# Performance work log

Hardware: AMD Instinct MI355X
Metric: run time of the kernel (lower is better)

The kernel has to match this reference:

```python
"""One inference step of a 4-layer hybrid streaming encoder trunk, run for two request groups that share
the same weights.

Per layer (pre-RMSNorm everywhere, plain residual adds):
  x += 0.5 * SwiGLU_1(norm(x))                                  macaron half-step FFN
  x += W_out [ MLA heads | RWKV-7 heads ](norm(x))               parallel head groups, one input / one output projection
  x += CrossAttn(norm(x), memory K/V)                            4-head attention into 256 memory tokens
  x += 0.5 * SwiGLU_2(norm(x))                                  macaron half-step FFN
final RMSNorm.
All token mixing is chunk-causal with CHUNK = 64 (MLA: block-causal chunk mask; RWKV-7: per-token forward recurrence).

Inputs:
  x_prompt    (BATCH, SEQ, D_MODEL)        first SEQ frames of BATCH new streams, positions 0..SEQ-1
  x_sample    (DEC_BATCH, DEC_SEQ, D_MODEL) next frames of DEC_BATCH running streams, positions PAST_LEN..
  mem_prompt  (BATCH, N_MEM, D_MODEL)      memory tokens of the prompt group
  cache_ckv   (DEPTH, DEC_BATCH, PAST_LEN, KV_RANK)   normalised MLA latents of past frames
  cache_krope (DEPTH, DEC_BATCH, PAST_LEN, DR)        rotated decoupled MLA keys of past frames
  cache_mem_k, cache_mem_v (DEPTH, DEC_BATCH, N_MEM, MEM_HEADS, MEM_HD)  memory keys / values
  state_wkv   (DEPTH, DEC_BATCH, H_B, N_B, N_B)       RWKV-7 matrix state (value x key)
  state_shift (DEPTH, DEC_BATCH, 1, D_SHIFT)          last projected RWKV row (token-shift buffer)
  weights with a leading DEPTH axis, final_norm (D_MODEL,)

Returns (y_prompt, y_sample,
         ckv_prompt (DEPTH, BATCH, SEQ, KV_RANK), krope_prompt (DEPTH, BATCH, SEQ, DR),
         mem_k_prompt, mem_v_prompt (DEPTH, BATCH, N_MEM, MEM_HEADS, MEM_HD),
         wkv_prompt (DEPTH, BATCH, H_B, N_B, N_B), shift_prompt (DEPTH, BATCH, 1, D_SHIFT),
         ckv_sample (DEPTH, DEC_BATCH, DEC_SEQ, KV_RANK), krope_sample (DEPTH, DEC_BATCH, DEC_SEQ, DR),
         wkv_sample (DEPTH, DEC_BATCH, H_B, N_B, N_B), shift_sample (DEPTH, DEC_BATCH, 1, D_SHIFT))
"""
import math
import jax
import jax.numpy as jnp
from jax import lax

D_MODEL = 1024
BATCH = 4
SEQ = 4096
DEPTH = 4
DEC_BATCH = 32
DEC_SEQ = 64
PAST_LEN = 2048

CHUNK = 64
Q_BLOCK = 128
H_A = 8
DN = 64
DR = 32
DV = 64
Q_RANK = 256
KV_RANK = 128
ROPE_THETA = 10000.0
MLA_SCALE = 1.0 / math.sqrt(DN + DR)
H_B = 8
N_B = 64
D_B = H_B * N_B
W_RANK = 64
A_RANK = 64
G_RANK = 128
D_MIX = H_A * DV + D_B
D_SHIFT = 3 * D_B + W_RANK + A_RANK + G_RANK
D_IN = Q_RANK + KV_RANK + DR + D_SHIFT
N_MEM = 256
MEM_HEADS = 4
MEM_HD = D_MODEL // MEM_HEADS
D_FF = 2816
EPS = 1e-6
GN_EPS = 64e-5
NEG_INF = -1e30


def rmsnorm(x, g):
    xf = x.astype(jnp.float32)
    y = xf * lax.rsqrt(jnp.mean(xf * xf, axis=-1, keepdims=True) + EPS)
    return (y * g.astype(jnp.float32)).astype(x.dtype)


def swiglu_half(x, g, w_gate, w_up, w_down):
    h = rmsnorm(x, g)
    return x + 0.5 * ((jax.nn.silu(h @ w_gate) * (h @ w_up)) @ w_down)


def rope(x, pos):
    half = DR // 2
    inv = ROPE_THETA ** (-jnp.arange(half, dtype=jnp.float32) / half)
    ang = pos.astype(jnp.float32)[:, None] * inv[None, :]
    shp = (1, pos.shape[0]) + (1,) * (x.ndim - 3) + (half,)
    cos = jnp.cos(ang).reshape(shp)
    sin = jnp.sin(ang).reshape(shp)
    xf = x.astype(jnp.float32)
    x1, x2 = xf[..., :half], xf[..., half:]
    return jnp.concatenate([x1 * cos - x2 * sin, x1 * sin + x2 * cos], axis=-1).astype(x.dtype)


def mla_block(q_lat, q_rope, q_pos, c_kv, k_rope, k_pos):
    s = (jnp.einsum('bqhc,bkc->bhqk', q_lat, c_kv)
         + jnp.einsum('bqhr,bkr->bhqk', q_rope, k_rope)).astype(jnp.float32) * MLA_SCALE
    limit = (q_pos // CHUNK + 1) * CHUNK
    mask = k_pos[None, :] < limit[:, None]
    s = jnp.where(mask[None, None], s, NEG_INF)
    p = jax.nn.softmax(s, axis=-1).astype(c_kv.dtype)
    return jnp.einsum('bhqk,bkc->bqhc', p, c_kv)


def wkv_scan(r, w, k, v, kk, a, s0):
    def step(S, inp):
        r_t, w_t, k_t, v_t, kk_t, a_t = inp
        sa = jnp.einsum('bhvk,bhk->bhv', S, -kk_t)
        S = (S * w_t[:, :, None, :] + sa[..., None] * (kk_t * a_t)[:, :, None, :]
             + v_t[..., None] * k_t[:, :, None, :])
        return S, jnp.einsum('bhvk,bhk->bhv', S, r_t)
    tm = lambda z: jnp.moveaxis(z, 1, 0)
    S, y = lax.scan(step, s0.astype(jnp.float32), (tm(r), tm(w), tm(k), tm(v), tm(kk), tm(a)))
    return S, jnp.moveaxis(y, 0, 1)


def token_mixer(h, pos, k_pos, ckv_past, krope_past, wkv0, shift0, lp):
    f32 = jnp.float32
    b, t, _ = h.shape
    proj = h @ lp['w_in']
    c_q, c_kv, k_r, p_b = jnp.split(proj, [Q_RANK, Q_RANK + KV_RANK, Q_RANK + KV_RANK + DR], axis=-1)
    q = (rmsnorm(c_q, lp['q_norm']) @ lp['w_uq']).reshape(b, t, H_A, DN + DR)
    q_rope = rope(q[..., DN:], pos)
    q_lat = jnp.einsum('bthd,hcd->bthc', q[..., :DN], lp['w_uk'])
    c_kv = rmsnorm(c_kv, lp['kv_norm'])
    k_r = rope(k_r, pos)
    if ckv_past is None:
        ckv_all, kr_all = c_kv, k_r
    else:
        ckv_all = jnp.concatenate([ckv_past, c_kv], axis=1)
        kr_all = jnp.concatenate([krope_past, k_r], axis=1)
    if t > Q_BLOCK:
        nb = t // Q_BLOCK
        to_blocks = lambda z: jnp.moveaxis(z.reshape((b, nb, Q_BLOCK) + z.shape[2:]), 1, 0)
        o = lax.map(lambda args: mla_block(args[0], args[1], args[2], ckv_all, kr_all, k_pos),
                    (to_blocks(q_lat), to_blocks(q_rope), pos.reshape(nb, Q_BLOCK)))
        o_lat = jnp.moveaxis(o, 0, 1).reshape(b, t, H_A, KV_RANK)
    else:
        o_lat = mla_block(q_lat, q_rope, pos, ckv_all, kr_all, k_pos)
    y_a = jnp.einsum('bthc,hcv->bthv', o_lat, lp['w_uv']).reshape(b, t, H_A * DV)
    prev = jnp.concatenate([shift0, p_b[:, :-1]], axis=1)
    xs = p_b + lp['shift_mu'] * (prev - p_b)
    r, k, v, xw, xa, xg = jnp.split(
        xs, [D_B, 2 * D_B, 3 * D_B, 3 * D_B + W_RANK, 3 * D_B + W_RANK + A_RANK], axis=-1)
    z = (lp['w0'] + jnp.tanh(xw) @ lp['w_up']).astype(f32)
    decay = jnp.exp(-jnp.exp(-jax.nn.softplus(-z) - 0.5))
    a = jax.nn.sigmoid((lp['a0'] + xa @ lp['a_up']).astype(f32))
    g = jax.nn.sigmoid(xg) @ lp['g_up']
    heads = lambda u: u.astype(f32).reshape(b, t, H_B, N_B)
    r_h, k_h, v_h, a_h, w_h = heads(r), heads(k), heads(v), heads(a), heads(decay)
    kk = k_h * lp['k_k'].astype(f32).reshape(H_B, N_B)
    kk = kk * lax.rsqrt(jnp.sum(kk * kk, axis=-1, keepdims=True) + 1e-12)
    k_h = k_h * (1.0 + (a_h - 1.0) * lp['k_a'].astype(f32).reshape(H_B, N_B))
    wkv, y = wkv_scan(r_h, w_h, k_h, v_h, kk, a_h, wkv0)
    mu = jnp.mean(y, axis=-1, keepdims=True)
    var = jnp.mean(jnp.square(y - mu), axis=-1, keepdims=True)
    y = ((y - mu) * lax.rsqrt(var + GN_EPS) * lp['gn_gain'].astype(f32).reshape(H_B, N_B)
         + lp['gn_bias'].astype(f32).reshape(H_B, N_B))
    y = y + jnp.sum(r_h * k_h * lp['r_k'].astype(f32), axis=-1, keepdims=True) * v_h
    y_b = y.reshape(b, t, D_B).astype(h.dtype) * g
    out = jnp.concatenate([y_a, y_b], axis=-1) @ lp['w_out']
    return out, c_kv, k_r, wkv.astype(wkv0.dtype), p_b[:, -1:]


def mem_kv(mem, lp):
    b = mem.shape[0]
    m = rmsnorm(mem, lp['mem_kv_norm'])
    mk = (m @ lp['w_mk']).reshape(b, N_MEM, MEM_HEADS, MEM_HD)
    mv = (m @ lp['w_mv']).reshape(b, N_MEM, MEM_HEADS, MEM_HD)
    return mk, mv


def mem_attend(x, mk, mv, lp):
    b, t, _ = x.shape
    h = rmsnorm(x, lp['xattn_norm'])
    q = (h @ lp['w_mq']).reshape(b, t, MEM_HEADS, MEM_HD)
    s = jnp.einsum('bqhd,bmhd->bhqm', q, mk).astype(jnp.float32) / math.sqrt(MEM_HD)
    p = jax.nn.softmax(s, axis=-1).astype(x.dtype)
    o = jnp.einsum('bhqm,bmhd->bqhd', p, mv).reshape(b, t, D_MODEL)
    return x + o @ lp['w_mo']


def layer(x, pos, k_pos, ckv_past, krope_past, wkv0, shift0, mk, mv, lp):
    x = swiglu_half(x, lp['ffn1_norm'], lp['ffn1_w_gate'], lp['ffn1_w_up'], lp['ffn1_w_down'])
    y, c_kv, k_r, wkv, shift = token_mixer(rmsnorm(x, lp['mix_norm']), pos, k_pos,
                                           ckv_past, krope_past, wkv0, shift0, lp)
    x = x + y
    x = mem_attend(x, mk, mv, lp)
    x = swiglu_half(x, lp['ffn2_norm'], lp['ffn2_w_gate'], lp['ffn2_w_up'], lp['ffn2_w_down'])
    return x, c_kv, k_r, wkv, shift


def setup_inputs(seed: int = 0) -> dict:
    key = jax.random.key(seed)
    keys = jax.random.split(key, 64)
    ctr = [0]

    def nrm(shape, scale):
        kk = keys[ctr[0]]
        ctr[0] += 1
        return scale * jax.random.normal(kk, shape, jnp.float32)

    def gain(shape):
        return 1.0 + nrm(shape, 0.05)

    L, D = DEPTH, D_MODEL
    return {
        'x_prompt': nrm((BATCH, SEQ, D), 1.0),
        'x_sample': nrm((DEC_BATCH, DEC_SEQ, D), 1.0),
        'mem_prompt': nrm((BATCH, N_MEM, D), 1.0),
        'cache_ckv': nrm((L, DEC_BATCH, PAST_LEN, KV_RANK), 1.0),
        'cache_krope': nrm((L, DEC_BATCH, PAST_LEN, DR), 1.0),
        'cache_mem_k': nrm((L, DEC_BATCH, N_MEM, MEM_HEADS, MEM_HD), 1.0),
        'cache_mem_v': nrm((L, DEC_BATCH, N_MEM, MEM_HEADS, MEM_HD), 1.0),
        'state_wkv': nrm((L, DEC_BATCH, H_B, N_B, N_B), 0.5),
        'state_shift': nrm((L, DEC_BATCH, 1, D_SHIFT), 1.0),
        'ffn1_norm': gain((L, D)),
        'ffn1_w_gate': nrm((L, D, D_FF), D ** -0.5),
        'ffn1_w_up': nrm((L, D, D_FF), D ** -0.5),
        'ffn1_w_down': nrm((L, D_FF, D), D_FF ** -0.5),
        'mix_norm': gain((L, D)),
        'w_in': nrm((L, D, D_IN), D ** -0.5),
        'q_norm': gain((L, Q_RANK)),
        'w_uq': nrm((L, Q_RANK, H_A * (DN + DR)), Q_RANK ** -0.5),
        'kv_norm': gain((L, KV_RANK)),
        'w_uk': nrm((L, H_A, KV_RANK, DN), KV_RANK ** -0.5),
        'w_uv': nrm((L, H_A, KV_RANK, DV), KV_RANK ** -0.5),
        'shift_mu': jax.nn.sigmoid(nrm((L, D_SHIFT), 1.0)),
        'w0': -2.0 + nrm((L, D_B), 0.5),
        'w_up': nrm((L, W_RANK, D_B), 0.5 * W_RANK ** -0.5),
        'a0': nrm((L, D_B), 0.5),
        'a_up': nrm((L, A_RANK, D_B), A_RANK ** -0.5),
        'g_up': nrm((L, G_RANK, D_B), G_RANK ** -0.5),
        'k_k': 0.85 + nrm((L, D_B), 0.05),
        'k_a': 1.0 + nrm((L, D_B), 0.05),
        'r_k': nrm((L, H_B, N_B), 0.1),
        'gn_gain': gain((L, D_B)),
        'gn_bias': nrm((L, D_B), 0.02),
        'w_out': nrm((L, D_MIX, D), D_MIX ** -0.5),
        'xattn_norm': gain((L, D)),
        'mem_kv_norm': gain((L, D)),
        'w_mq': nrm((L, D, D), D ** -0.5),
        'w_mk': nrm((L, D, D), D ** -0.5),
        'w_mv': nrm((L, D, D), D ** -0.5),
        'w_mo': nrm((L, D, D), D ** -0.5),
        'ffn2_norm': gain((L, D)),
        'ffn2_w_gate': nrm((L, D, D_FF), D ** -0.5),
        'ffn2_w_up': nrm((L, D, D_FF), D ** -0.5),
        'ffn2_w_down': nrm((L, D_FF, D), D_FF ** -0.5),
        'final_norm': gain((D,)),
    }


def reference(x_prompt, x_sample, mem_prompt, cache_ckv, cache_krope, cache_mem_k, cache_mem_v,
              state_wkv, state_shift, ffn1_norm, ffn1_w_gate, ffn1_w_up, ffn1_w_down, mix_norm, w_in,
              q_norm, w_uq, kv_norm, w_uk, w_uv, shift_mu, w0, w_up, a0, a_up, g_up, k_k, k_a, r_k,
              gn_gain, gn_bias, w_out, xattn_norm, mem_kv_norm, w_mq, w_mk, w_mv, w_mo,
              ffn2_norm, ffn2_w_gate, ffn2_w_up, ffn2_w_down, final_norm):
    b_p = x_prompt.shape[0]
    t_s = x_sample.shape[1]
    pos_p = jnp.arange(x_prompt.shape[1], dtype=jnp.int32)
    pos_s = PAST_LEN + jnp.arange(t_s, dtype=jnp.int32)
    kpos_s = jnp.arange(PAST_LEN + t_s, dtype=jnp.int32)
    wkv_zero = jnp.zeros((b_p, H_B, N_B, N_B), x_prompt.dtype)
    shift_zero = jnp.zeros((b_p, 1, D_SHIFT), x_prompt.dtype)
    xp, xs = x_prompt, x_sample
    ckv_p, kr_p, mk_p, mv_p, wkv_p, sh_p = [], [], [], [], [], []
    ckv_s, kr_s, wkv_s, sh_s = [], [], [], []
    for l in range(DEPTH):
        lp = {
            'ffn1_norm': ffn1_norm[l], 'ffn1_w_gate': ffn1_w_gate[l], 'ffn1_w_up': ffn1_w_up[l],
            'ffn1_w_down': ffn1_w_down[l], 'mix_norm': mix_norm[l], 'w_in': w_in[l],
            'q_norm': q_norm[l], 'w_uq': w_uq[l], 'kv_norm': kv_norm[l], 'w_uk': w_uk[l],
            'w_uv': w_uv[l], 'shift_mu': shift_mu[l], 'w0': w0[l], 'w_up': w_up[l], 'a0': a0[l],
            'a_up': a_up[l], 'g_up': g_up[l], 'k_k': k_k[l], 'k_a': k_a[l], 'r_k': r_k[l],
            'gn_gain': gn_gain[l], 'gn_bias': gn_bias[l], 'w_out': w_out[l],
            'xattn_norm': xattn_norm[l], 'mem_kv_norm': mem_kv_norm[l], 'w_mq': w_mq[l],
            'w_mk': w_mk[l], 'w_mv': w_mv[l], 'w_mo': w_mo[l], 'ffn2_norm': ffn2_norm[l],
            'ffn2_w_gate': ffn2_w_gate[l], 'ffn2_w_up': ffn2_w_up[l], 'ffn2_w_down': ffn2_w_down[l],
        }
        mk, mv = mem_kv(mem_prompt, lp)
        xp, c1, k1, s1, h1 = layer(xp, pos_p, pos_p, None, None, wkv_zero, shift_zero, mk, mv, lp)
        ckv_p.append(c1); kr_p.append(k1); mk_p.append(mk); mv_p.append(mv)
        wkv_p.append(s1); sh_p.append(h1)
        xs, c2, k2, s2, h2 = layer(xs, pos_s, kpos_s, cache_ckv[l], cache_krope[l], state_wkv[l],
                                   state_shift[l], cache_mem_k[l], cache_mem_v[l], lp)
        ckv_s.append(c2); kr_s.append(k2); wkv_s.append(s2); sh_s.append(h2)
    y_prompt = rmsnorm(xp, final_norm)
    y_sample = rmsnorm(xs, final_norm)
    return (y_prompt, y_sample,
            jnp.stack(ckv_p), jnp.stack(kr_p), jnp.stack(mk_p), jnp.stack(mv_p),
            jnp.stack(wkv_p), jnp.stack(sh_p),
            jnp.stack(ckv_s), jnp.stack(kr_s), jnp.stack(wkv_s), jnp.stack(sh_s))
```

## Files before the change

### kernel.hip

```cpp
#include <hip/hip_runtime.h>
#include <hip/hip_cooperative_groups.h>
#include <stdint.h>
#include <stdio.h>
namespace cg = cooperative_groups;

typedef unsigned short u16;
using bf16x8 = __attribute__((ext_vector_type(8))) short;
using f32x4 = __attribute__((ext_vector_type(4))) float;
using f32x16 = __attribute__((ext_vector_type(16))) float;

#ifndef REP_WHICH
#define REP_WHICH 0
#endif
#ifndef N_LAUNCH_PER_PHASE
#define N_LAUNCH_PER_PHASE 0
#endif

constexpr int TP = 16384, TS = 2048, T = TP + TS, NL = 4;
constexpr int DFF = 2816, DIN = 2208, DINP = 2304, DSH = 1792;
constexpr int NTHR = 512;
constexpr int SMEM_BYTES = 139264 + 2048;
constexpr int SMEM_ITEM = 139264 + 1024;
constexpr float QSCALE = 0.10206207261596577f * 1.4426950408889634f;
constexpr float XSCALE = 0.0625f * 1.4426950408889634f;

constexpr size_t OO_Y = 0;
constexpr size_t OO_CKVP = OO_Y + (size_t)T * 1024;
constexpr size_t OO_KRP = OO_CKVP + (size_t)NL * 4 * 4096 * 128;
constexpr size_t OO_MKP = OO_KRP + (size_t)NL * 4 * 4096 * 32;
constexpr size_t OO_MVP = OO_MKP + (size_t)NL * 4 * 256 * 1024;
constexpr size_t OO_WKVP = OO_MVP + (size_t)NL * 4 * 256 * 1024;
constexpr size_t OO_SHP = OO_WKVP + (size_t)NL * 4 * 8 * 4096;
constexpr size_t OO_CKVS = OO_SHP + (size_t)NL * 4 * DSH;
constexpr size_t OO_KRS = OO_CKVS + (size_t)NL * 32 * 64 * 128;
constexpr size_t OO_WKVS = OO_KRS + (size_t)NL * 32 * 64 * 32;
constexpr size_t OO_SHS = OO_WKVS + (size_t)NL * 32 * 8 * 4096;
constexpr size_t OO_END = OO_SHS + (size_t)NL * 32 * DSH;

constexpr size_t al256(size_t x) { return (x + 255) & ~(size_t)255; }
constexpr size_t W_X = 0;
constexpr size_t W_XB = W_X + al256((size_t)T * 1024 * 4);
constexpr size_t W_SSQ = W_XB + al256((size_t)T * 1024 * 2);
constexpr size_t W_ACT = W_SSQ + al256((size_t)T * 4 * 4);
constexpr size_t W_WB = W_ACT;
constexpr size_t W_BB = W_WB + al256((size_t)T * 512 * 4);
constexpr size_t W_GB = W_BB + al256((size_t)T * 512 * 4);
constexpr size_t W_QX = W_ACT;
constexpr size_t W_PROJ = W_ACT + al256((size_t)T * DFF * 2);
constexpr size_t W_AO = W_PROJ;
constexpr size_t W_CQB = W_PROJ + al256((size_t)T * DINP * 2);
constexpr size_t W_A2 = W_CQB + al256((size_t)T * 256 * 2);
constexpr size_t W_QB = W_A2 + al256((size_t)T * 256 * 2);
constexpr size_t W_XO = W_QB;
constexpr size_t W_RB = W_QB + al256((size_t)T * 1280 * 2);
constexpr size_t W_KB = W_RB + al256((size_t)T * 512 * 4);
constexpr size_t W_VB = W_KB + al256((size_t)T * 512 * 4);
constexpr size_t W_KKB = W_VB + al256((size_t)T * 512 * 4);
constexpr size_t W_KP = W_KKB + al256((size_t)T * 512 * 4);
constexpr size_t W_KS = W_KP + al256((size_t)4 * 4096 * 160 * 2);
constexpr size_t W_VTP = W_KS + al256((size_t)32 * 2112 * 160 * 2);
constexpr size_t W_VTS = W_VTP + al256((size_t)4 * 128 * 4096 * 2);
constexpr size_t W_MKP = W_VTS + al256((size_t)32 * 128 * 2112 * 2);
constexpr size_t W_MVTP = W_MKP + al256((size_t)NL * 16 * 65536 * 2);
constexpr size_t W_MKS = W_MVTP + al256((size_t)NL * 16 * 65536 * 2);
constexpr size_t W_MVTS = W_MKS + al256((size_t)128 * 65536 * 2);
constexpr size_t W_MB = W_MVTS + al256((size_t)128 * 65536 * 2);
constexpr size_t W_ROPE = W_MB + al256((size_t)1024 * 1024 * 2);
constexpr size_t W_CNT = W_ROPE + al256((size_t)4096 * 16 * 8);
constexpr size_t W_YB = W_CNT + 32768;
constexpr size_t W_CQ = W_YB + al256((size_t)T * 512 * 4);
constexpr size_t W_WT = W_CQ + al256((size_t)2304 * 4096 * 4);
constexpr size_t W_CRR = W_PROJ + al256((size_t)T * 1536 * 2);
constexpr size_t W_CPT = W_CQB;
static_assert(W_CRR + (size_t)2304 * 4096 * 2 <= W_CQB, "RRt must fit behind AO");
static_assert((size_t)2304 * 4096 * 2 <= 2 * al256((size_t)T * 256 * 2), "Pt must fit in CQB+A2");
constexpr size_t WE_GU1 = 0;
constexpr size_t WE_D1 = WE_GU1 + (size_t)5632 * 1024;
constexpr size_t WE_IN = WE_D1 + (size_t)1024 * DFF;
constexpr size_t WE_Q = WE_IN + (size_t)DINP * 1024;
constexpr size_t WE_RW = WE_Q + (size_t)1280 * 256;
constexpr size_t WE_OUT = WE_RW + (size_t)1536 * 256;
constexpr size_t WE_MQ = WE_OUT + (size_t)1024 * 1536;
constexpr size_t WE_MK = WE_MQ + (size_t)1024 * 1024;
constexpr size_t WE_MV = WE_MK + (size_t)1024 * 1024;
constexpr size_t WE_MO = WE_MV + (size_t)1024 * 1024;
constexpr size_t WE_GU2 = WE_MO + (size_t)1024 * 1024;
constexpr size_t WE_D2 = WE_GU2 + (size_t)5632 * 1024;
constexpr size_t WE_LAYER = WE_D2 + (size_t)1024 * DFF;
constexpr size_t W_END = W_WT + al256(WE_LAYER * NL * 2);

enum { I_XP = 0, I_XS, I_MEMP, I_CCKV, I_CKR, I_CMK, I_CMV, I_SWKV, I_SSH, I_F1N, I_F1G, I_F1U, I_F1D, I_MIXN, I_WIN,
       I_QN, I_WUQ, I_KVN, I_WUK, I_WUV, I_MU, I_W0, I_WUP, I_A0, I_AUP, I_GUP, I_KK, I_KA, I_RK, I_GNG, I_GNB, I_WOUT,
       I_XN, I_MKVN, I_WMQ, I_WMK, I_WMV, I_WMO, I_F2N, I_F2G, I_F2U, I_F2D, I_FN, N_IN };

struct Params {
  const float* in[N_IN];
  float* out;
  char* ws;
  int ph_lo, ph_hi;
};

typedef const __attribute__((address_space(4))) Params& KPR;

typedef __bf16 bf2_t __attribute__((ext_vector_type(2)));
typedef float f2_t __attribute__((ext_vector_type(2)));
__device__ __forceinline__ u16 f2bf(float f) { __bf16 b = (__bf16)f; return __builtin_bit_cast(u16, b); }
__device__ __forceinline__ float bf2f(u16 h) { return __uint_as_float(((unsigned)h) << 16); }
__device__ __forceinline__ unsigned pack2(float a, float b) { f2_t v = {a, b}; bf2_t r = __builtin_convertvector(v, bf2_t); return __builtin_bit_cast(unsigned, r); }
__device__ __forceinline__ float wave_sum(float x) {
#pragma unroll
  for (int o = 32; o; o >>= 1) x += __shfl_xor(x, o);
  return x;
}
__device__ __forceinline__ float dpp_sum8(float x) {
  x += __int_as_float(__builtin_amdgcn_update_dpp(0, __float_as_int(x), 0xB1, 0xF, 0xF, false));
  x += __int_as_float(__builtin_amdgcn_update_dpp(0, __float_as_int(x), 0x4E, 0xF, 0xF, false));
  x += __int_as_float(__builtin_amdgcn_update_dpp(0, __float_as_int(x), 0x141, 0xF, 0xF, false));
  return x;
}
__device__ __forceinline__ int tidx() { int t = threadIdx.x; asm volatile("" : "+v"(t)); return t; }
__device__ __forceinline__ float fma_s(float a, float b, float c) { float d; asm("v_fma_f32 %0, %1, %2, %3" : "=v"(d) : "v"(a), "v"(b), "v"(c)); return d; }
__device__ __forceinline__ float sub_s(float a, float b) { float d; asm("v_sub_f32 %0, %1, %2" : "=v"(d) : "v"(a), "v"(b)); return d; }
__device__ __forceinline__ float add_s(float a, float b) { float d; asm("v_add_f32 %0, %1, %2" : "=v"(d) : "v"(a), "v"(b)); return d; }
__device__ __forceinline__ float mul_s(float a, float b) { float d; asm("v_mul_f32 %0, %1, %2" : "=v"(d) : "v"(a), "v"(b)); return d; }
__device__ __forceinline__ float sigmoidf_(float x) { return 1.f / (1.f + __expf(-x)); }

constexpr int BM = 256, BK = 64, HALF = 128, HT = HALF * BK;

__device__ __forceinline__ int lds_byte(int r, int c) {
  int st = (r >> 4) * 2 + (c >> 5), rr = r & 15, cc = c & 31, ob = rr * 64 + cc * 2;
  return st * 1024 + (ob ^ (((ob >> 9) & 1) << 5));
}
__device__ __forceinline__ void stage_rc(int b, int& R, int& C) {
  int st = b / 1024, sb = b % 1024, swz = sb ^ (((sb >> 9) & 1) << 5);
  R = (st >> 1) * 16 + swz / 64; C = (st & 1) * 32 + (swz % 64) / 2;
}

__device__ __forceinline__ void tile_map(int tile, int nM, int nN, int& pm, int& pn) {
  const int ntiles = nM * nN;
  int wgid = tile;
  { int q = ntiles / 8, r = ntiles % 8, xcd = wgid % 8, off = wgid / 8;
    wgid = (xcd < r ? xcd * (q + 1) : r * (q + 1) + (xcd - r) * q) + off; }
  int nig = 8 * nN, gid = wgid / nig, fm = gid * 8, gsz = min(nM - fm, 8);
  pm = fm + ((wgid % nig) % gsz); pn = (wgid % nig) / gsz;
}

template <class Epi>
__device__ __forceinline__ void gemm_tile(const u16* __restrict__ A, const u16* __restrict__ Bt, const int K,
                                          const int pm, const int pn, Epi epi) {
  extern __shared__ __attribute__((aligned(16))) char smem[];
  u16* shm = (u16*)smem;
#define SA(b, h) (shm + ((b) * 2 + (h)) * HT)
#define SB(b, h) (shm + (4 + (b) * 2 + (h)) * HT)
#define STAGE(P, BASE, br, kt) do { const u16* _gb = BASE + ((long)(br) * K + (long)(kt) * BK); \
    __builtin_amdgcn_global_load_lds((const unsigned*)((const char*)_gb + so0), \
        (__attribute__((address_space(3))) unsigned*)((char*)(P) + wu16), 16, 0, 0); \
    __builtin_amdgcn_global_load_lds((const unsigned*)((const char*)_gb + so1), \
        (__attribute__((address_space(3))) unsigned*)((char*)(P) + wu16 + 8192), 16, 0, 0); } while (0)
#define LDA(dst, b, h) for (int m = 0; m < 4; ++m) for (int k = 0; k < 2; ++k) \
    dst[m][k] = *reinterpret_cast<const bf16x8*>((char*)SA(b, h) + lds_byte(wr * 64 + m * 16 + fr, k * 32 + fq * 8))
#define LDB(dst, b, h) for (int n = 0; n < 2; ++n) for (int k = 0; k < 2; ++k) \
    dst[n][k] = *reinterpret_cast<const bf16x8*>((char*)SB(b, h) + lds_byte(wc * 32 + n * 16 + fr, k * 32 + fq * 8))
#define MMA(ai, bj, At_, Bt_) do { __builtin_amdgcn_s_setprio(1); \
    for (int m = 0; m < 4; ++m) for (int n = 0; n < 2; ++n) for (int k = 0; k < 2; ++k) \
      acc[ai][bj][m][n] = __builtin_amdgcn_mfma_f32_16x16x32_bf16(At_[m][k], Bt_[n][k], acc[ai][bj][m][n], 0, 0, 0); \
    __builtin_amdgcn_s_setprio(0); } while (0)
#define WAIT_V(n) asm volatile("s_waitcnt vmcnt(" #n ")" ::: "memory")
#define WAIT_L(n) asm volatile("s_waitcnt lgkmcnt(" #n ")" ::: "memory")
#define BAR __builtin_amdgcn_s_barrier()
#define SCHED __builtin_amdgcn_sched_barrier(0)
  const int tid_ = tidx();
  const int wid = tid_ >> 6, lane = tid_ & 63, wr = wid >> 2, wc = wid & 3, fr = lane & 15, fq = lane >> 4;
  const int nt = K / BK;
  const int wu16 = __builtin_amdgcn_readfirstlane(tid_ >> 6) * 1024;
  {
    unsigned so0, so1;
    { int _r, _c; stage_rc(tid_ * 16, _r, _c); so0 = (unsigned)(_r * K + _c) * 2u;
      stage_rc(tid_ * 16 + 8192, _r, _c); so1 = (unsigned)(_r * K + _c) * 2u; }
    const int brow = pm * BM, bcol = pn * BM;
    f32x4 acc[2][2][4][2] = {};
    bf16x8 At[4][2], B0[2][2], B1[2][2];
    STAGE(SB(0, 0), Bt, bcol, 0); STAGE(SA(0, 0), A, brow, 0);
    STAGE(SB(0, 1), Bt, bcol + HALF, 0); STAGE(SA(0, 1), A, brow + HALF, 0);
    if (wr == 1) BAR;
    WAIT_V(4); BAR;
    STAGE(SB(1, 0), Bt, bcol, 1); STAGE(SA(1, 0), A, brow, 1); STAGE(SB(1, 1), Bt, bcol + HALF, 1);
    WAIT_V(6); BAR;
    for (int t = 0; t < nt - 2; t += 2) {
      LDB(B0, 0, 0); SCHED; LDA(At, 0, 0); STAGE(SA(1, 1), A, brow + HALF, t + 1);
      WAIT_L(8); BAR; WAIT_L(0); MMA(0, 0, At, B0); BAR; SCHED;
      LDB(B1, 0, 1); STAGE(SB(0, 0), Bt, bcol, t + 2);
      BAR; WAIT_L(0); MMA(0, 1, At, B1); BAR;
      LDA(At, 0, 1); STAGE(SA(0, 0), A, brow, t + 2);
      BAR; WAIT_L(0); MMA(1, 0, At, B0); BAR; SCHED;
      STAGE(SB(0, 1), Bt, bcol + HALF, t + 2);
      WAIT_V(6); BAR; MMA(1, 1, At, B1); BAR;
      LDB(B0, 1, 0); SCHED; LDA(At, 1, 0); STAGE(SA(0, 1), A, brow + HALF, t + 2);
      WAIT_L(8); BAR; WAIT_L(0); MMA(0, 0, At, B0); BAR; SCHED;
      LDB(B1, 1, 1); STAGE(SB(1, 0), Bt, bcol, t + 3);
      BAR; WAIT_L(0); MMA(0, 1, At, B1); BAR;
      LDA(At, 1, 1); STAGE(SA(1, 0), A, brow, t + 3);
      BAR; WAIT_L(0); MMA(1, 0, At, B0); BAR; SCHED;
      STAGE(SB(1, 1), Bt, bcol + HALF, t + 3);
      WAIT_V(6); BAR; MMA(1, 1, At, B1); BAR;
    }
    { LDB(B0, 0, 0); LDA(At, 0, 0); STAGE(SA(1, 1), A, brow + HALF, nt - 1);
      BAR; WAIT_L(0); MMA(0, 0, At, B0); BAR;
      LDB(B1, 0, 1); BAR; WAIT_L(0); MMA(0, 1, At, B1); BAR;
      LDA(At, 0, 1); WAIT_V(4); BAR; WAIT_L(0); MMA(1, 0, At, B0); MMA(1, 1, At, B1); BAR; }
    { LDB(B0, 1, 0); LDA(At, 1, 0); WAIT_V(2); BAR; WAIT_L(0); MMA(0, 0, At, B0); BAR;
      LDB(B1, 1, 1); WAIT_V(0); BAR; WAIT_L(0); MMA(0, 1, At, B1); BAR;
      LDA(At, 1, 1); BAR; WAIT_L(0); MMA(1, 0, At, B0); MMA(1, 1, At, B1); BAR; }
    if (wr == 0) BAR;
    float* stg = (float*)smem;
    int tx = tid_;
    asm volatile("" : "+v"(tx));
    const int ewr = tx >> 8, ewc = (tx >> 6) & 3, efr = tx & 15, efq = (tx >> 4) & 3;
#define EPI_HALF(ai) do { \
    __syncthreads(); \
    _Pragma("unroll") for (int bj = 0; bj < 2; ++bj) _Pragma("unroll") for (int m = 0; m < 4; ++m) \
    _Pragma("unroll") for (int n = 0; n < 2; ++n) _Pragma("unroll") for (int j = 0; j < 4; ++j) \
      stg[(ewr * 64 + m * 16 + efq * 4 + j) * 260 + bj * HALF + ewc * 32 + n * 16 + efr] = acc[ai][bj][m][n][j]; \
    __syncthreads(); \
    for (int i = 0; i < 8; ++i) { \
      int item = i * NTHR + tx; int rl = item >> 5, qp = item & 31; \
      int cl = (qp >> 2) * 32 + (qp & 3) * 4; \
      float4 v0 = *(const float4*)(stg + rl * 260 + cl), v1 = *(const float4*)(stg + rl * 260 + cl + 16); \
      int row = brow + ai * HALF + rl; \
      float ss = epi.apply4(row, bcol + cl, v0, v1); \
      if (Epi::kSsq) { \
        ss += __shfl_xor(ss, 1); ss += __shfl_xor(ss, 2); ss += __shfl_xor(ss, 4); ss += __shfl_xor(ss, 8); ss += __shfl_xor(ss, 16); \
        if (qp == 0) epi.ssq_out(row, pn, ss); \
      } \
    } } while (0)
    EPI_HALF(0);
    EPI_HALF(1);
#undef EPI_HALF
    __syncthreads();
  }
#undef SA
#undef SB
#undef STAGE
#undef LDA
#undef LDB
#undef MMA
}

template <class Epi>
__device__ __forceinline__ void gemm_phase(const u16* __restrict__ A, const u16* __restrict__ Bt, const int K,
                                           const int nM, const int nN, const int rot, Epi epi) {
  const int G = gridDim.x;
  for (int tile = (int)((blockIdx.x + G - (rot % G)) % G); tile < nM * nN; tile += G) {
    int pm, pn; tile_map(tile, nM, nN, pm, pn);
    gemm_tile(A, Bt, K, pm, pn, epi);
  }
}

__device__ __forceinline__ float rstd_from_ssq(const float* ssq, int row) {
  float4 s = *(const float4*)(ssq + (size_t)row * 4);
  return rsqrtf((s.x + s.y + s.z + s.w) * (1.f / 1024.f) + 1e-6f);
}
__device__ __forceinline__ uint2 pack4(float4 v) { uint2 w; w.x = pack2(v.x, v.y); w.y = pack2(v.z, v.w); return w; }
__device__ __forceinline__ float silu_mul(float g, float u) { return g / (1.f + __expf(-g)) * u; }
struct EpiGU {
  static constexpr bool kSsq = false;
  const float* ssq; u16* act;
  __device__ __forceinline__ float apply4(int row, int c0, float4 g, float4 u) const {
    float rs = rstd_from_ssq(ssq, row);
    float4 o = make_float4(silu_mul(g.x * rs, u.x * rs), silu_mul(g.y * rs, u.y * rs), silu_mul(g.z * rs, u.z * rs), silu_mul(g.w * rs, u.w * rs));
    *(uint2*)(act + (size_t)row * DFF + ((c0 & ~31) >> 1) + (c0 & 15)) = pack4(o);
    return 0.f;
  }
  __device__ __forceinline__ void ssq_out(int, int, float) const {}
};
struct EpiRes {
  static constexpr bool kSsq = true;
  float* x; u16* xb; float* ssq; float coef;
  __device__ __forceinline__ float apply4(int row, int c0, float4 v0, float4 v1) const {
    size_t i = (size_t)row * 1024 + c0;
    float4 a = *(const float4*)(x + i), b = *(const float4*)(x + i + 16);
    a.x += coef * v0.x; a.y += coef * v0.y; a.z += coef * v0.z; a.w += coef * v0.w;
    b.x += coef * v1.x; b.y += coef * v1.y; b.z += coef * v1.z; b.w += coef * v1.w;
    *(float4*)(x + i) = a; *(float4*)(x + i + 16) = b;
    *(uint2*)(xb + i) = pack4(a); *(uint2*)(xb + i + 16) = pack4(b);
    return a.x * a.x + a.y * a.y + a.z * a.z + a.w * a.w + b.x * b.x + b.y * b.y + b.z * b.z + b.w * b.w;
  }
  __device__ __forceinline__ void ssq_out(int row, int pn, float v) const { ssq[(size_t)row * 4 + pn] = v; }
};
struct EpiScaleBf {
  static constexpr bool kSsq = false;
  const float* ssq; u16* o; int ld;
  __device__ __forceinline__ float apply4(int row, int c0, float4 v0, float4 v1) const {
    float rs = rstd_from_ssq(ssq, row);
    size_t i = (size_t)row * ld + c0;
    *(uint2*)(o + i) = pack4(make_float4(v0.x * rs, v0.y * rs, v0.z * rs, v0.w * rs));
    *(uint2*)(o + i + 16) = pack4(make_float4(v1.x * rs, v1.y * rs, v1.z * rs, v1.w * rs));
    return 0.f;
  }
  __device__ __forceinline__ void ssq_out(int, int, float) const {}
};
struct EpiQ {
  static constexpr bool kSsq = false;
  u16* qb; const float2* rope;
  __device__ __forceinline__ float apply4(int row, int c0, float4 v0, float4 v1) const {
    if (c0 < 1024) {
      size_t i = (size_t)row * 1280 + (c0 >> 7) * 160 + (c0 & 127);
      *(uint2*)(qb + i) = pack4(v0); *(uint2*)(qb + i + 16) = pack4(v1);
    } else {
      int h = (c0 - 1024) >> 5, f0 = c0 & 15;
      int pos = row < TP ? (row & 4095) : (2048 + ((row - TP) & 63));
      const float2* cs = rope + pos * 16 + f0;
      float2 c_0 = cs[0], c_1 = cs[1], c_2 = cs[2], c_3 = cs[3];
      size_t i = (size_t)row * 1280 + h * 160 + 128 + f0;
      *(uint2*)(qb + i) = pack4(make_float4(v0.x * c_0.x - v1.x * c_0.y, v0.y * c_1.x - v1.y * c_1.y, v0.z * c_2.x - v1.z * c_2.y, v0.w * c_3.x - v1.w * c_3.y));
      *(uint2*)(qb + i + 16) = pack4(make_float4(v0.x * c_0.y + v1.x * c_0.x, v0.y * c_1.y + v1.y * c_1.x, v0.z * c_2.y + v1.z * c_2.x, v0.w * c_3.y + v1.w * c_3.x));
    }
    return 0.f;
  }
  __device__ __forceinline__ void ssq_out(int, int, float) const {}
};
__device__ __forceinline__ float decay_f(float z) {
  float nz = -z;
  float sp = fmaxf(nz, 0.f) + __logf(1.f + __expf(-fabsf(nz)));
  return __expf(-__expf(-sp - 0.5f));
}
struct EpiRW {
  static constexpr bool kSsq = false;
  const float* w0; const float* a0; const float* ka; char* ws;
  __device__ __forceinline__ void acol(size_t i, int c, float4 v) const {
    float* bb = (float*)(ws + W_BB); float* kb = (float*)(ws + W_KB); const float* kkb = (const float*)(ws + W_KKB);
    float4 a_0 = *(const float4*)(a0 + c), k_a = *(const float4*)(ka + c), kk = *(const float4*)(kkb + i), k = *(const float4*)(kb + i);
    float4 a = make_float4(sigmoidf_(a_0.x + v.x), sigmoidf_(a_0.y + v.y), sigmoidf_(a_0.z + v.z), sigmoidf_(a_0.w + v.w));
    *(float4*)(bb + i) = make_float4(kk.x * a.x, kk.y * a.y, kk.z * a.z, kk.w * a.w);
    *(float4*)(kb + i) = make_float4(k.x * (1.f + (a.x - 1.f) * k_a.x), k.y * (1.f + (a.y - 1.f) * k_a.y), k.z * (1.f + (a.z - 1.f) * k_a.z), k.w * (1.f + (a.w - 1.f) * k_a.w));
  }
  __device__ __forceinline__ float apply4(int row, int c0, float4 v0, float4 v1) const {
    if (c0 < 512) {
      float* wb = (float*)(ws + W_WB);
      float4 z0 = *(const float4*)(w0 + c0), z1 = *(const float4*)(w0 + c0 + 16);
      size_t i = (size_t)row * 512 + c0;
      *(float4*)(wb + i) = make_float4(decay_f(z0.x + v0.x), decay_f(z0.y + v0.y), decay_f(z0.z + v0.z), decay_f(z0.w + v0.w));
      *(float4*)(wb + i + 16) = make_float4(decay_f(z1.x + v1.x), decay_f(z1.y + v1.y), decay_f(z1.z + v1.z), decay_f(z1.w + v1.w));
    } else if (c0 < 1024) {
      int c = c0 - 512; size_t i = (size_t)row * 512 + c;
      acol(i, c, v0); acol(i + 16, c + 16, v1);
    } else {
      u16* gb = (u16*)(ws + W_GB);
      size_t i = (size_t)row * 512 + (c0 - 1024);
      *(uint2*)(gb + i) = pack4(v0); *(uint2*)(gb + i + 16) = pack4(v1);
    }
    return 0.f;
  }
  __device__ __forceinline__ void ssq_out(int, int, float) const {}
};
template <bool ISV>
struct EpiMem {
  static constexpr bool kSsq = false;
  float* of; u16* ob;
  __device__ __forceinline__ void quad(int row, int col, float4 v) const {
    *(float4*)(of + (size_t)row * 1024 + col) = v;
    int b = row >> 8, m = row & 255, h = col >> 8, d = col & 255;
    if (ISV) {
      u16* o = ob + (size_t)((b * 4 + h) * 256 + d) * 256 + m;
      o[0] = f2bf(v.x); o[256] = f2bf(v.y); o[512] = f2bf(v.z); o[768] = f2bf(v.w);
    } else {
      *(uint2*)(ob + (size_t)((b * 4 + h) * 256 + m) * 256 + d) = pack4(v);
    }
  }
  __device__ __forceinline__ float apply4(int row, int c0, float4 v0, float4 v1) const {
    quad(row, c0, v0); quad(row, c0 + 16, v1);
    return 0.f;
  }
  __device__ __forceinline__ void ssq_out(int, int, float) const {}
};

template <class F>
__device__ __forceinline__ void tconv(u16* dst, int ldd, int N, int K, int rot, F f) {
  extern __shared__ __attribute__((aligned(16))) char smem[];
  float* t = (float*)smem;
  const int nk = K / 64, nt = (N / 64) * nk, G = gridDim.x;
  const int tid = tidx(), a = tid >> 6, c = tid & 63;
  for (int tile = (int)((blockIdx.x + G - (rot % G)) % G); tile < nt; tile += G) {
    int n0 = (tile / nk) * 64, k0 = (tile % nk) * 64;
    __syncthreads();
#pragma unroll
    for (int i = 0; i < 8; ++i) { int kk = a + 8 * i; t[kk * 65 + c] = f(k0 + kk, n0 + c); }
    __syncthreads();
#pragma unroll
    for (int i = 0; i < 8; ++i) { int nn = a + 8 * i; dst[(size_t)(n0 + nn) * ldd + k0 + c] = f2bf(t[c * 65 + nn]); }
  }
}

template <class F>
__device__ __forceinline__ void tconv_v(u16* dst, int ldd, int N, int K, int vb, int nvb, F f) {
  extern __shared__ __attribute__((aligned(16))) char smem[];
  float* t = (float*)smem;
  const int nk = K / 64, nt = (N / 64) * nk;
  const int tid = tidx(), a = tid >> 6, c = tid & 63;
  for (int tile = vb; tile < nt; tile += nvb) {
    int n0 = (tile / nk) * 64, k0 = (tile % nk) * 64;
    __syncthreads();
#pragma unroll
    for (int i = 0; i < 8; ++i) { int kk = a + 8 * i; t[kk * 65 + c] = f(k0 + kk, n0 + c); }
    __syncthreads();
#pragma unroll
    for (int i = 0; i < 8; ++i) { int nn = a + 8 * i; dst[(size_t)(n0 + nn) * ldd + k0 + c] = f2bf(t[c * 65 + nn]); }
  }
  __syncthreads();
}

template <int DK, int DV, int RPG>
__device__ __forceinline__ void attn_item(const u16* __restrict__ Qb, int ldq, int nrows, const u16* __restrict__ Kb, int ldk,
                                          const u16* __restrict__ Vtb, int ldvt, int nkeys, u16* __restrict__ Ob, int ldo) {
  extern __shared__ __attribute__((aligned(16))) char smem[];
  constexpr int KS = DK + 8, VS = 68;
  u16* sK = (u16*)smem;
  u16* sV = sK + 64 * KS;
  const int tid = tidx(), wid = tid >> 6, lane = tid & 63, q = lane & 31, hh = lane >> 5;
  const int row = wid * 32 + q;
  const bool active = (wid * 32) < nrows;
  bf16x8 qf[DK / 16];
  if (active) {
#pragma unroll
    for (int ks = 0; ks < DK / 16; ++ks) qf[ks] = *(const bf16x8*)(Qb + (size_t)row * ldq + ks * 16 + hh * 8);
  }
  f32x16 o[DV / 32];
#pragma unroll
  for (int dt = 0; dt < DV / 32; ++dt)
#pragma unroll
    for (int i = 0; i < 16; ++i) o[dt][i] = 0.f;
  float mrun = -1e30f, lrun = 0.f;
  const int nkt = nkeys >> 6;
  constexpr int KCH = (64 * (DK / 8) + NTHR - 1) / NTHR;
  static_assert(DV == 128 && KCH <= 4, "staging registers are written out by hand");
  uint4 kr0, kr1, kr2, kr3, vr0, vr1;
#define AT_KL(N_, kt_) { const int c = tid + N_ * NTHR; if (N_ < KCH && c < 64 * (DK / 8)) { const int r = c / (DK / 8), cc = c % (DK / 8); \
      kr##N_ = *(const uint4*)(Kb + (size_t)((kt_) * 64 + r) * ldk + cc * 8); } }
#define AT_VL(N_, kt_) { const int c = tid + N_ * NTHR; const int r = c >> 3, cc = c & 7; vr##N_ = *(const uint4*)(Vtb + (size_t)r * ldvt + (kt_) * 64 + cc * 8); }
#define AT_GLOAD(kt_) do { AT_KL(0, kt_) AT_KL(1, kt_) AT_KL(2, kt_) AT_KL(3, kt_) AT_VL(0, kt_) AT_VL(1, kt_) } while (0)
#define AT_KS(N_) { const int c = tid + N_ * NTHR; if (N_ < KCH && c < 64 * (DK / 8)) { const int r = c / (DK / 8), cc = c % (DK / 8); *(uint4*)(sK + r * KS + cc * 8) = kr##N_; } }
#define AT_VS(N_) { const int c = tid + N_ * NTHR; const int r = c >> 3, cc = c & 7; uint2* d = (uint2*)(sV + r * VS + cc * 8); \
      const uint4 t_ = vr##N_; d[0] = make_uint2(t_.x, t_.y); d[1] = make_uint2(t_.z, t_.w); }
  AT_GLOAD(0);
  for (int kt = 0; kt < nkt; ++kt) {
    __syncthreads();
    AT_KS(0) AT_KS(1) AT_KS(2) AT_KS(3) AT_VS(0) AT_VS(1)
    __syncthreads();
    if (kt + 1 < nkt) AT_GLOAD(kt + 1);
    if (active) {
      f32x16 s0, s1;
#pragma unroll
      for (int i = 0; i < 16; ++i) { s0[i] = 0.f; s1[i] = 0.f; }
#pragma unroll
      for (int ks = 0; ks < DK / 16; ++ks) {
        bf16x8 a0 = *(const bf16x8*)(sK + q * KS + ks * 16 + hh * 8);
        bf16x8 a1 = *(const bf16x8*)(sK + (32 + q) * KS + ks * 16 + hh * 8);
        s0 = __builtin_amdgcn_mfma_f32_32x32x16_bf16(a0, qf[ks], s0, 0, 0, 0);
        s1 = __builtin_amdgcn_mfma_f32_32x32x16_bf16(a1, qf[ks], s1, 0, 0, 0);
      }
      float mx = s0[0];
#pragma unroll
      for (int i = 1; i < 16; ++i) mx = fmaxf(mx, s0[i]);
#pragma unroll
      for (int i = 0; i < 16; ++i) mx = fmaxf(mx, s1[i]);
      mx = fmaxf(mx, __shfl_xor(mx, 32));
      float mn = fmaxf(mrun, mx);
      float alpha = __builtin_amdgcn_exp2f(mrun - mn);
      mrun = mn;
      float ps = 0.f;
#pragma unroll
      for (int i = 0; i < 16; ++i) { s0[i] = __builtin_amdgcn_exp2f(sub_s(s0[i], mn)); ps = add_s(ps, s0[i]); }
#pragma unroll
      for (int i = 0; i < 16; ++i) { s1[i] = __builtin_amdgcn_exp2f(sub_s(s1[i], mn)); ps = add_s(ps, s1[i]); }
      lrun = lrun * alpha + ps;
#pragma unroll
      for (int dt = 0; dt < DV / 32; ++dt)
#pragma unroll
        for (int i = 0; i < 16; ++i) o[dt][i] = mul_s(o[dt][i], alpha);
#pragma unroll
      for (int kb = 0; kb < 2; ++kb)
#pragma unroll
        for (int s = 0; s < 2; ++s) {
          union { bf16x8 v; unsigned u[4]; } pf;
#pragma unroll
          for (int jj = 0; jj < 4; ++jj) {
            float e0 = kb ? s1[8 * s + 2 * jj] : s0[8 * s + 2 * jj];
            float e1 = kb ? s1[8 * s + 2 * jj + 1] : s0[8 * s + 2 * jj + 1];
            pf.u[jj] = pack2(e0, e1);
          }
          const int kbase = kb * 32 + s * 16 + 4 * hh;
#pragma unroll
          for (int dt = 0; dt < DV / 32; ++dt) {
            const u16* vp = sV + (dt * 32 + q) * VS + kbase;
            union { bf16x8 v; uint2 u[2]; } vf;
            vf.u[0] = *(const uint2*)vp; vf.u[1] = *(const uint2*)(vp + 8);
            o[dt] = __builtin_amdgcn_mfma_f32_32x32x16_bf16(vf.v, pf.v, o[dt], 0, 0, 0);
          }
        }
    }
  }
  if (active) {
    lrun += __shfl_xor(lrun, 32);
    float inv = 1.f / lrun;
    u16* op = Ob + (size_t)(row / RPG) * ldo + (size_t)(row % RPG) * DV;
#pragma unroll
    for (int dt = 0; dt < DV / 32; ++dt)
#pragma unroll
      for (int g = 0; g < 4; ++g) {
        uint2 w;
        w.x = pack2(o[dt][4 * g] * inv, o[dt][4 * g + 1] * inv);
        w.y = pack2(o[dt][4 * g + 2] * inv, o[dt][4 * g + 3] * inv);
        *(uint2*)(op + dt * 32 + 8 * g + 4 * hh) = w;
      }
  }
}

#undef AT_GLOAD
#undef AT_KL
#undef AT_VL
#undef AT_KS
#undef AT_VS
__device__ __forceinline__ float dpp_sum16(float x) {
  x += __int_as_float(__builtin_amdgcn_update_dpp(0, __float_as_int(x), 0xB1, 0xF, 0xF, false));
  x += __int_as_float(__builtin_amdgcn_update_dpp(0, __float_as_int(x), 0x4E, 0xF, 0xF, false));
  x += __int_as_float(__builtin_amdgcn_update_dpp(0, __float_as_int(x), 0x141, 0xF, 0xF, false));
  x += __int_as_float(__builtin_amdgcn_update_dpp(0, __float_as_int(x), 0x140, 0xF, 0xF, false));
  return x;
}
__device__ __forceinline__ void scan_item(KPR p, int l, int g0, int h, int half, int nsteps, const float* S0, float* Sout) {
  extern __shared__ __attribute__((aligned(16))) char smem[];
  float* sT = (float*)smem;
  float* sV = sT + 5 * 4096;
  const float* src0 = (const float*)(p.ws + W_RB) + h * 64; const float* src1 = (const float*)(p.ws + W_WB) + h * 64;
  const float* src2 = (const float*)(p.ws + W_KB) + h * 64; const float* src3 = (const float*)(p.ws + W_KKB) + h * 64;
  const float* src4 = (const float*)(p.ws + W_BB) + h * 64;
  const float* VB = (const float*)(p.ws + W_VB) + h * 64 + half * 32;
  float* YB = (float*)(p.ws + W_YB) + h * 64 + half * 32;
  const int tid = tidx();
  const int il = tid >> 4, sub = tid & 15, j0 = sub * 4, i = half * 32 + il;
  float s[4];
#pragma unroll
  for (int j = 0; j < 4; ++j) s[j] = S0 ? S0[i * 64 + j0 + j] : 0.f;
  float4 pa0, pa1, pa2, pa3, pa4, pb0, pb1, pb2, pb3, pb4, pfv;
  const int e0 = tid, e1 = tid + NTHR;
  const int st0 = e0 >> 4, c40 = (e0 & 15) * 4, st1 = e1 >> 4, c41 = (e1 & 15) * 4;
  const int stv = tid >> 3, c4v = (tid & 7) * 4;
#define SC_GL1(x, c0_) pa##x = *(const float4*)(src##x + (size_t)(g0 + (c0_) + st0) * 512 + c40); \
                       pb##x = *(const float4*)(src##x + (size_t)(g0 + (c0_) + st1) * 512 + c41);
#define SC_GLOAD(c0_) do { SC_GL1(0, c0_) SC_GL1(1, c0_) SC_GL1(2, c0_) SC_GL1(3, c0_) SC_GL1(4, c0_) \
    pfv = *(const float4*)(VB + (size_t)(g0 + (c0_) + stv) * 512 + c4v); } while (0)
#define SC_ST1(x) *(float4*)(sT + x * 4096 + st0 * 64 + c40) = pa##x; *(float4*)(sT + x * 4096 + st1 * 64 + c41) = pb##x;
  SC_GLOAD(0);
  for (int c0 = 0; c0 < nsteps; c0 += 64) {
    __syncthreads();
    SC_ST1(0) SC_ST1(1) SC_ST1(2) SC_ST1(3) SC_ST1(4)
    *(float4*)(sV + stv * 32 + c4v) = pfv;
    __syncthreads();
    if (c0 + 64 < nsteps) SC_GLOAD(c0 + 64);
#define SC_LD(S, st_) do { const int _s = (st_) < 64 ? (st_) : 63; \
      S##r = *(const float4*)(sT + _s * 64 + j0); S##w = *(const float4*)(sT + 4096 + _s * 64 + j0); \
      S##k = *(const float4*)(sT + 8192 + _s * 64 + j0); S##q = *(const float4*)(sT + 12288 + _s * 64 + j0); \
      S##b = *(const float4*)(sT + 16384 + _s * 64 + j0); S##v = sV[_s * 32 + il]; } while (0)
#define SC_STEP(S, st_) do { \
      float sa = -dpp_sum16(fma_s(s[1], S##q.y, mul_s(s[0], S##q.x)) + fma_s(s[3], S##q.w, mul_s(s[2], S##q.z))); \
      s[0] = fma_s(sa, S##b.x, fma_s(s[0], S##w.x, mul_s(S##v, S##k.x))); \
      s[1] = fma_s(sa, S##b.y, fma_s(s[1], S##w.y, mul_s(S##v, S##k.y))); \
      s[2] = fma_s(sa, S##b.z, fma_s(s[2], S##w.z, mul_s(S##v, S##k.z))); \
      s[3] = fma_s(sa, S##b.w, fma_s(s[3], S##w.w, mul_s(S##v, S##k.w))); \
      float y = dpp_sum16(fma_s(s[1], S##r.y, mul_s(s[0], S##r.x)) + fma_s(s[3], S##r.w, mul_s(s[2], S##r.z))); \
      ykeep = (sub == ((st_) & 15)) ? y : ykeep; } while (0)
    float4 Ar, Aw, Ak, Aq, Ab, Br, Bw, Bk, Bq, Bb, Cr, Cw, Ck, Cq, Cb, Dr, Dw, Dk, Dq, Db;
    float Av, Bv, Cv, Dv, ykeep = 0.f;
    SC_LD(A, 0); SC_LD(B, 1); SC_LD(C, 2);
    for (int st = 0; st < 64; st += 4) {
      SC_LD(D, st + 3); SC_STEP(A, st);
      SC_LD(A, st + 4); SC_STEP(B, st + 1);
      SC_LD(B, st + 5); SC_STEP(C, st + 2);
      SC_LD(C, st + 6); SC_STEP(D, st + 3);
      if ((st & 15) == 12) YB[(size_t)(g0 + c0 + (st - 12) + sub) * 512 + il] = ykeep;
    }
  }
#undef SC_LD
#undef SC_STEP
#undef SC_GLOAD
#undef SC_GL1
#undef SC_ST1
  *(float4*)(Sout + i * 64 + j0) = make_float4(s[0], s[1], s[2], s[3]);
}

constexpr int LS = 68;
constexpr int LBUF = 64 * LS;
constexpr int LH = 72;

__device__ __forceinline__ void split8(const float* x, bf16x8& hi, bf16x8& lo) {
  union { bf16x8 v; unsigned u[4]; } H, Lo;
#pragma unroll
  for (int j = 0; j < 4; ++j) {
    const unsigned h = pack2(x[2 * j], x[2 * j + 1]);
    H.u[j] = h;
    Lo.u[j] = pack2(x[2 * j] - __uint_as_float(h << 16), x[2 * j + 1] - __uint_as_float(h & 0xffff0000u));
  }
  hi = H.v; lo = Lo.v;
}
template <int AM, int AK, int BKS, int BN>
__device__ __forceinline__ void mm64(const float* A, const float* B, f32x4 (&acc)[2], int m0, int n0, int lane) {
  const int lr = lane & 15, lq = lane >> 4;
#pragma unroll
  for (int ks = 0; ks < 2; ++ks) {
    const int k0 = ks * 32 + lq * 8;
    float a[8];
    if (AK == 1) {
      float4 x0 = *(const float4*)(A + (m0 + lr) * AM + k0), x1 = *(const float4*)(A + (m0 + lr) * AM + k0 + 4);
      a[0] = x0.x; a[1] = x0.y; a[2] = x0.z; a[3] = x0.w; a[4] = x1.x; a[5] = x1.y; a[6] = x1.z; a[7] = x1.w;
    } else {
#pragma unroll
      for (int j = 0; j < 8; ++j) a[j] = A[(m0 + lr) * AM + (k0 + j) * AK];
    }
    bf16x8 ah, al; split8(a, ah, al);
#pragma unroll
    for (int nt = 0; nt < 2; ++nt) {
      const int n = n0 + nt * 16 + lr;
      float b[8];
      if (BKS == 1) {
        float4 x0 = *(const float4*)(B + n * BN + k0), x1 = *(const float4*)(B + n * BN + k0 + 4);
        b[0] = x0.x; b[1] = x0.y; b[2] = x0.z; b[3] = x0.w; b[4] = x1.x; b[5] = x1.y; b[6] = x1.z; b[7] = x1.w;
      } else {
#pragma unroll
        for (int j = 0; j < 8; ++j) b[j] = B[(k0 + j) * BKS + n * BN];
      }
      bf16x8 bh, bl; split8(b, bh, bl);
      acc[nt] = __builtin_amdgcn_mfma_f32_16x16x32_bf16(ah, bh, acc[nt], 0, 0, 0);
      acc[nt] = __builtin_amdgcn_mfma_f32_16x16x32_bf16(ah, bl, acc[nt], 0, 0, 0);
      acc[nt] = __builtin_amdgcn_mfma_f32_16x16x32_bf16(al, bh, acc[nt], 0, 0, 0);
    }
  }
}
#define MM_ZERO(acc) do { acc[0] = f32x4{0.f, 0.f, 0.f, 0.f}; acc[1] = f32x4{0.f, 0.f, 0.f, 0.f}; } while (0)
#define MM_FOREACH(acc, BODY) do { _Pragma("unroll") for (int nt_ = 0; nt_ < 2; ++nt_) _Pragma("unroll") for (int rg_ = 0; rg_ < 4; ++rg_) { \
    const int m = m0 + lq * 4 + rg_, n = n0 + nt_ * 16 + lr; const float val = acc[nt_][rg_]; BODY } } while (0)

__device__ __forceinline__ void cprep_item(KPR p, int grow0, int h, int cid) {
  extern __shared__ __attribute__((aligned(16))) char smem[];
  float* B0 = (float*)smem; float* B1 = B0 + LBUF; float* B2 = B1 + LBUF; float* B3 = B2 + LBUF;
  float* B4 = B3 + LBUF; float* B5 = B4 + LBUF; float* B6 = B5 + LBUF; float* B7 = B6 + LBUF;
  float* wC = (float*)(smem + 139264);
  const int tid = tidx(), wid = tid >> 6, lane = tid & 63, lr = lane & 15, lq = lane >> 4;
  const int m0 = (wid >> 1) * 16, n0 = (wid & 1) * 32;
  const float* WB = (const float*)(p.ws + W_WB) + h * 64; const float* KKB = (const float*)(p.ws + W_KKB) + h * 64;
  const float* BB = (const float*)(p.ws + W_BB) + h * 64; const float* KB = (const float*)(p.ws + W_KB) + h * 64;
  const float* RB = (const float*)(p.ws + W_RB) + h * 64; const float* VB = (const float*)(p.ws + W_VB) + h * 64;
  f32x4 acc[2];
  __syncthreads();
#pragma unroll
  for (int q = 0; q < 2; ++q) {
    const int e = tid + q * NTHR, t = e >> 4, c4 = (e & 15) * 4;
    const size_t gi = (size_t)(grow0 + t) * 512 + c4;
    *(float4*)(B0 + t * LS + c4) = *(const float4*)(WB + gi);
    float4 kk = *(const float4*)(KKB + gi);
    *(float4*)(B1 + t * LS + c4) = make_float4(-kk.x, -kk.y, -kk.z, -kk.w);
    *(float4*)(B2 + t * LS + c4) = *(const float4*)(BB + gi);
    *(float4*)(B3 + t * LS + c4) = *(const float4*)(KB + gi);
    *(float4*)(B4 + t * LS + c4) = *(const float4*)(RB + gi);
  }
  __syncthreads();
  {
    const int j = tid & 63, sg = tid >> 6;
    float wv[8];
#pragma unroll
    for (int u = 0; u < 8; ++u) wv[u] = B0[(sg * 8 + u) * LS + j];
#pragma unroll
    for (int u = 1; u < 8; ++u) wv[u] *= wv[u - 1];
    float* segp = B5;
    segp[sg * 64 + j] = wv[7];
    __syncthreads();
    float pre = 1.f;
    for (int u = 0; u < sg; ++u) pre *= segp[u * 64 + j];
#pragma unroll
    for (int u = 0; u < 8; ++u) B0[(sg * 8 + u) * LS + j] = wv[u] * pre;
    if (sg == 7) wC[j] = wv[7] * pre;
  }
  __syncthreads();
  for (int e = tid; e < 4096; e += NTHR) {
    const int t = e >> 6, j = e & 63, o = t * LS + j;
    const float wt = B0[o], wp = t ? B0[o - LS] : 1.f, iw = 1.f / wt;
    B1[o] *= wp; B2[o] *= iw; B3[o] *= iw; B4[o] *= wt;
  }
  __syncthreads();
  MM_ZERO(acc); mm64<LS, 1, 1, LS>(B2, B1, acc, m0, n0, lane);
  MM_FOREACH(acc, { const float v = m < n ? val : 0.f; B5[m * LS + n] = v; B6[m * LS + n] = v + (m == n ? 1.f : 0.f); });
  __syncthreads();
  MM_ZERO(acc); mm64<LS, 1, LS, 1>(B5, B5, acc, m0, n0, lane);
  MM_FOREACH(acc, { B7[m * LS + n] = val; });
  __syncthreads();
  for (int it = 0; it < 5; ++it) {
    MM_ZERO(acc); mm64<LS, 1, LS, 1>(B6, B7, acc, m0, n0, lane);
    f32x4 acc2[2]; MM_ZERO(acc2);
    if (it < 4) mm64<LS, 1, LS, 1>(B7, B7, acc2, m0, n0, lane);
    __syncthreads();
    MM_FOREACH(acc, { B6[m * LS + n] += val; });
    if (it < 4) MM_FOREACH(acc2, { B7[m * LS + n] = val; });
    __syncthreads();
  }
  MM_ZERO(acc); mm64<1, LS, LS, 1>(B1, B6, acc, m0, n0, lane);
  MM_FOREACH(acc, { B5[m * LS + n] = val; });
  MM_ZERO(acc); mm64<LS, 1, 1, LS>(B3, B1, acc, m0, n0, lane);
  MM_FOREACH(acc, { B0[m * LS + n] = m < n ? val : 0.f; });
  __syncthreads();
  MM_ZERO(acc); mm64<LS, 1, LS, 1>(B0, B6, acc, m0, n0, lane);
  MM_FOREACH(acc, { B7[m * LS + n] = val; });
  __syncthreads();
  MM_ZERO(acc); mm64<LS, 1, 1, LS>(B2, B4, acc, m0, n0, lane);
  {
    f32x4 acc2[2]; MM_ZERO(acc2); mm64<LS, 1, 1, LS>(B3, B4, acc2, m0, n0, lane);
    __syncthreads();
    MM_FOREACH(acc, { B0[m * LS + n] = m <= n ? val : 0.f; });
    MM_FOREACH(acc2, { B1[m * LS + n] = m <= n ? val : 0.f; });
  }
  __syncthreads();
  {
    u16* RRT = (u16*)(p.ws + W_CRR) + (size_t)cid * 4096;
    MM_ZERO(acc); mm64<1, LS, 1, LS>(B0, B5, acc, m0, n0, lane);
    MM_FOREACH(acc, { RRT[m * 64 + n] = f2bf(val + B4[m * LS + n]); });
    MM_ZERO(acc); mm64<LS, 1, LS, 1>(B7, B0, acc, m0, n0, lane);
    MM_FOREACH(acc, { B6[m * LS + n] = val + B1[m * LS + n]; });
  }
  __syncthreads();
  for (int e = tid; e < 4096; e += NTHR) {
    const int t = e >> 6, j = e & 63, o = t * LS + j;
    const float wc = wC[j];
    B2[o] *= wc; B3[o] *= wc;
  }
#pragma unroll
  for (int q = 0; q < 2; ++q) {
    const int e = tid + q * NTHR, t = e >> 4, c4 = (e & 15) * 4;
    *(float4*)(B4 + t * LS + c4) = *(const float4*)(VB + (size_t)(grow0 + t) * 512 + c4);
  }
  __syncthreads();
  {
    float* YB = (float*)(p.ws + W_YB) + h * 64;
    MM_ZERO(acc); mm64<1, LS, LS, 1>(B6, B4, acc, m0, n0, lane);
    MM_FOREACH(acc, { YB[(size_t)(grow0 + m) * 512 + n] = val; });
    u16* PT = (u16*)(p.ws + W_CPT) + (size_t)cid * 4096;
    MM_ZERO(acc); mm64<1, LS, 1, LS>(B2, B5, acc, m0, n0, lane);
    MM_FOREACH(acc, { PT[m * 64 + n] = f2bf(val + (m == n ? wC[m] : 0.f)); });
    MM_ZERO(acc); mm64<LS, 1, LS, 1>(B7, B2, acc, m0, n0, lane);
    MM_FOREACH(acc, { B0[m * LS + n] = val + B3[m * LS + n]; });
  }
  __syncthreads();
  {
    float* CQ = (float*)(p.ws + W_CQ) + (size_t)cid * 4096;
    MM_ZERO(acc); mm64<1, LS, LS, 1>(B4, B0, acc, m0, n0, lane);
    MM_FOREACH(acc, { CQ[m * 64 + n] = val; });
  }
}

__device__ __forceinline__ void phase_cprep(KPR p) {
  for (int id = blockIdx.x; id < 2304; id += gridDim.x) {
    if (id < 2048) { int b = id >> 9, h = (id >> 6) & 7, c = id & 63; cprep_item(p, b * 4096 + c * 64, h, id); }
    else { int k = id - 2048; cprep_item(p, TP + (k >> 3) * 64, k & 7, id); }
  }
}

__device__ __forceinline__ void cseq_item(KPR p, int g0, int h, int nch, int cid0, const float* S0, float* Sout) {
  extern __shared__ __attribute__((aligned(16))) char smem[];
  float* Sf = (float*)smem;
  float* Qf = Sf + LBUF;
  float* Yf = Qf + LBUF;
  u16* Rb = (u16*)(Yf + LBUF);
  u16* Pb = Rb + 64 * LH;
  const int tid = tidx(), wid = tid >> 6, lane = tid & 63, lr = lane & 15, lq = lane >> 4;
  const int m0 = (wid >> 1) * 16, n0 = (wid & 1) * 32;
  float* YB = (float*)(p.ws + W_YB) + h * 64;
  const u16* RRT = (const u16*)(p.ws + W_CRR) + (size_t)cid0 * 4096;
  const u16* PT = (const u16*)(p.ws + W_CPT) + (size_t)cid0 * 4096;
  const float* CQ = (const float*)(p.ws + W_CQ) + (size_t)cid0 * 4096;
  __syncthreads();
  for (int e = tid; e < 4096; e += NTHR) { const int i = e >> 6, j = e & 63; Sf[i * LS + j] = S0 ? S0[e] : 0.f; }
  const int hr = tid >> 3, hc = (tid & 7) * 8;
  const int f0t = tid >> 4, f0c = (tid & 15) * 4;
  uint4 pr, pp; float4 q0, q1, y0, y1;
#define CS_LOAD(c_) do { \
    pr = *(const uint4*)(RRT + (size_t)(c_) * 4096 + hr * 64 + hc); pp = *(const uint4*)(PT + (size_t)(c_) * 4096 + hr * 64 + hc); \
    q0 = *(const float4*)(CQ + (size_t)(c_) * 4096 + f0t * 64 + f0c); q1 = *(const float4*)(CQ + (size_t)(c_) * 4096 + (f0t + 32) * 64 + f0c); \
    y0 = *(const float4*)(YB + (size_t)(g0 + (c_) * 64 + f0t) * 512 + f0c); y1 = *(const float4*)(YB + (size_t)(g0 + (c_) * 64 + f0t + 32) * 512 + f0c); } while (0)
  CS_LOAD(0);
  for (int c = 0; c < nch; ++c) {
    __syncthreads();
    *(uint4*)(Rb + hr * LH + hc) = pr; *(uint4*)(Pb + hr * LH + hc) = pp;
    *(float4*)(Qf + f0t * LS + f0c) = q0; *(float4*)(Qf + (f0t + 32) * LS + f0c) = q1;
    *(float4*)(Yf + f0t * LS + f0c) = y0; *(float4*)(Yf + (f0t + 32) * LS + f0c) = y1;
    __syncthreads();
    if (c + 1 < nch) CS_LOAD(c + 1);
    f32x4 ay[2], as[2]; MM_ZERO(ay); MM_ZERO(as);
#pragma unroll
    for (int ks = 0; ks < 2; ++ks) {
      const int k0 = ks * 32 + lq * 8;
      const bf16x8 ra = *(const bf16x8*)(Rb + (m0 + lr) * LH + k0);
      float sa[8];
      { float4 x0 = *(const float4*)(Sf + (m0 + lr) * LS + k0), x1 = *(const float4*)(Sf + (m0 + lr) * LS + k0 + 4);
        sa[0] = x0.x; sa[1] = x0.y; sa[2] = x0.z; sa[3] = x0.w; sa[4] = x1.x; sa[5] = x1.y; sa[6] = x1.z; sa[7] = x1.w; }
      bf16x8 sah, sal; split8(sa, sah, sal);
#pragma unroll
      for (int nt = 0; nt < 2; ++nt) {
        const int n = n0 + nt * 16 + lr;
        float sb[8];
        { float4 x0 = *(const float4*)(Sf + n * LS + k0), x1 = *(const float4*)(Sf + n * LS + k0 + 4);
          sb[0] = x0.x; sb[1] = x0.y; sb[2] = x0.z; sb[3] = x0.w; sb[4] = x1.x; sb[5] = x1.y; sb[6] = x1.z; sb[7] = x1.w; }
        bf16x8 sbh, sbl; split8(sb, sbh, sbl);
        ay[nt] = __builtin_amdgcn_mfma_f32_16x16x32_bf16(ra, sbh, ay[nt], 0, 0, 0);
        ay[nt] = __builtin_amdgcn_mfma_f32_16x16x32_bf16(ra, sbl, ay[nt], 0, 0, 0);
        const bf16x8 pb = *(const bf16x8*)(Pb + n * LH + k0);
        as[nt] = __builtin_amdgcn_mfma_f32_16x16x32_bf16(sah, pb, as[nt], 0, 0, 0);
        as[nt] = __builtin_amdgcn_mfma_f32_16x16x32_bf16(sal, pb, as[nt], 0, 0, 0);
      }
    }
    MM_FOREACH(ay, { YB[(size_t)(g0 + c * 64 + m) * 512 + n] = val + Yf[m * LS + n]; });
    __syncthreads();
    MM_FOREACH(as, { Sf[m * LS + n] = val + Qf[m * LS + n]; });
  }
#undef CS_LOAD
  __syncthreads();
  for (int e = tid; e < 4096; e += NTHR) { const int i = e >> 6, j = e & 63; Sout[e] = Sf[i * LS + j]; }
}

__device__ __forceinline__ void phase_yfin(KPR p, int l) {
  const int tid = tidx(), wid = tid >> 6, lane = tid & 63;
  const float* YB = (const float*)(p.ws + W_YB); const float* RB = (const float*)(p.ws + W_RB); const float* KB = (const float*)(p.ws + W_KB);
  const float* VB = (const float*)(p.ws + W_VB); const u16* GB = (const u16*)(p.ws + W_GB); u16* AO = (u16*)(p.ws + W_AO);
  const float* rk = p.in[I_RK] + l * 512; const float* gng = p.in[I_GNG] + l * 512; const float* gnb = p.in[I_GNB] + l * 512;
  for (int g = blockIdx.x * 8 + wid; g < T; g += gridDim.x * 8) {
#pragma unroll 2
    for (int h = 0; h < 8; ++h) {
      size_t i = (size_t)g * 512 + h * 64 + lane;
      float y = YB[i];
      float mu = wave_sum(y) * (1.f / 64.f);
      float dlt = y - mu;
      float var = wave_sum(dlt * dlt) * (1.f / 64.f);
      float bon = wave_sum(RB[i] * KB[i] * rk[h * 64 + lane]);
      float v = dlt * rsqrtf(var + 64e-5f) * gng[h * 64 + lane] + gnb[h * 64 + lane] + bon * VB[i];
      AO[(size_t)g * 1536 + 1024 + h * 64 + lane] = f2bf(v * bf2f(GB[i]));
    }
  }
}

__device__ __forceinline__ void phase_init(KPR p) {
  const int G = gridDim.x, tid = tidx(), wid = tid >> 6, lane = tid & 63;
  const int gw = blockIdx.x * 8 + wid, nw = G * 8;
  if (blockIdx.x == 0) for (int i = tid; i < 8192; i += NTHR) ((int*)(p.ws + W_CNT))[i] = 0;
  {
    float* X = (float*)(p.ws + W_X); u16* XB = (u16*)(p.ws + W_XB); float* SSQ = (float*)(p.ws + W_SSQ);
    for (int g = gw; g < T; g += nw) {
      const float* src = g < TP ? p.in[I_XP] + (size_t)g * 1024 : p.in[I_XS] + (size_t)(g - TP) * 1024;
      float ss = 0.f;
#pragma unroll
      for (int i = 0; i < 4; ++i) {
        float4 v = *(const float4*)(src + i * 256 + lane * 4);
        *(float4*)(X + (size_t)g * 1024 + i * 256 + lane * 4) = v;
        uint2 w; w.x = pack2(v.x, v.y); w.y = pack2(v.z, v.w);
        *(uint2*)(XB + (size_t)g * 1024 + i * 256 + lane * 4) = w;
        ss += v.x * v.x + v.y * v.y + v.z * v.z + v.w * v.w;
      }
      ss = wave_sum(ss);
      if (lane == 0) *(float4*)(SSQ + (size_t)g * 4) = make_float4(ss, 0.f, 0.f, 0.f);
    }
  }
  {
    u16* MB = (u16*)(p.ws + W_MB);
    for (int g = gw; g < 1024; g += nw) {
      const float* src = p.in[I_MEMP] + (size_t)g * 1024;
      float4 v[4]; float ss = 0.f;
#pragma unroll
      for (int i = 0; i < 4; ++i) { v[i] = *(const float4*)(src + i * 256 + lane * 4); ss += v[i].x * v[i].x + v[i].y * v[i].y + v[i].z * v[i].z + v[i].w * v[i].w; }
      ss = wave_sum(ss);
      float rs = rsqrtf(ss * (1.f / 1024.f) + 1e-6f);
#pragma unroll
      for (int i = 0; i < 4; ++i) {
        uint2 w; w.x = pack2(v[i].x * rs, v[i].y * rs); w.y = pack2(v[i].z * rs, v[i].w * rs);
        *(uint2*)(MB + (size_t)g * 1024 + i * 256 + lane * 4) = w;
      }
    }
  }
  {
    float2* RT = (float2*)(p.ws + W_ROPE);
    for (int e = blockIdx.x * NTHR + tid; e < 4096 * 16; e += G * NTHR) {
      int pos = e >> 4, i = e & 15;
      float inv = powf(10000.f, -(float)i / 16.f);
      float ang = (float)pos * inv;
      float sn, cs; sincosf(ang, &sn, &cs);
      RT[e] = make_float2(cs, sn);
    }
  }
  int rot = 0;
  for (int l = 0; l < NL; ++l) {
    u16* WT = (u16*)(p.ws + W_WT) + (size_t)l * WE_LAYER;
    for (int f = 0; f < 2; ++f) {
      const float* nrm = p.in[f ? I_F2N : I_F1N] + l * 1024;
      const float* wg = p.in[f ? I_F2G : I_F1G] + (size_t)l * 1024 * DFF;
      const float* wu = p.in[f ? I_F2U : I_F1U] + (size_t)l * 1024 * DFF;
      const float* wd = p.in[f ? I_F2D : I_F1D] + (size_t)l * 1024 * DFF;
      tconv(WT + (f ? WE_GU2 : WE_GU1), 1024, 5632, 1024, rot, [=](int k, int n) {
        int j = (n >> 5) * 16 + (n & 15);
        const float* s = ((n >> 4) & 1) ? wu : wg;
        return nrm[k] * s[(size_t)k * DFF + j];
      });
      rot += 88 * 16;
      tconv(WT + (f ? WE_D2 : WE_D1), DFF, 1024, DFF, rot, [=](int k, int n) { return wd[(size_t)k * 1024 + n]; });
      rot += 16 * 44;
    }
    {
      const float* nrm = p.in[I_MIXN] + l * 1024; const float* w = p.in[I_WIN] + (size_t)l * 1024 * DIN;
      tconv(WT + WE_IN, 1024, DINP, 1024, rot, [=](int k, int n) { return n < DIN ? nrm[k] * w[(size_t)k * DIN + n] : 0.f; });
      rot += 36 * 16;
    }
    {
      const float* nrm = p.in[I_QN] + l * 256; const float* wuq = p.in[I_WUQ] + (size_t)l * 256 * 768;
      const float* wuk = p.in[I_WUK] + (size_t)l * 8 * 128 * 64;
      tconv(WT + WE_Q, 256, 1280, 256, rot, [=](int k, int n) {
        float r;
        if (n < 1024) {
          int h = n >> 7, c = n & 127;
          const float* a = wuq + (size_t)k * 768 + h * 96; const float* b = wuk + (size_t)(h * 128 + c) * 64;
          r = 0.f;
          for (int d = 0; d < 64; ++d) r += a[d] * b[d];
        } else {
          int hr = n - 1024;
          r = wuq[(size_t)k * 768 + (hr >> 5) * 96 + 64 + (hr & 31)];
        }
        return r * nrm[k] * QSCALE;
      });
      rot += 20 * 4;
    }
    {
      const float* wup = p.in[I_WUP] + (size_t)l * 64 * 512; const float* aup = p.in[I_AUP] + (size_t)l * 64 * 512;
      const float* gup = p.in[I_GUP] + (size_t)l * 128 * 512;
      tconv(WT + WE_RW, 256, 1536, 256, rot, [=](int k, int n) {
        if (n < 512) return k < 64 ? wup[k * 512 + n] : 0.f;
        if (n < 1024) return (k >= 64 && k < 128) ? aup[(k - 64) * 512 + n - 512] : 0.f;
        return k >= 128 ? gup[(k - 128) * 512 + n - 1024] : 0.f;
      });
      rot += 24 * 4;
    }
    {
      const float* wuv = p.in[I_WUV] + (size_t)l * 8 * 128 * 64; const float* wo = p.in[I_WOUT] + (size_t)l * 1024 * 1024;
      tconv(WT + WE_OUT, 1536, 1024, 1536, rot, [=](int k, int n) {
        if (k < 1024) {
          int h = k >> 7, c = k & 127;
          const float* a = wuv + (size_t)(h * 128 + c) * 64; const float* b = wo + (size_t)(h * 64) * 1024 + n;
          float r = 0.f;
          for (int v = 0; v < 64; ++v) r += a[v] * b[(size_t)v * 1024];
          return r;
        }
        return wo[(size_t)(512 + k - 1024) * 1024 + n];
      });
      rot += 16 * 24;
    }
    {
      const float* nx = p.in[I_XN] + l * 1024; const float* nm = p.in[I_MKVN] + l * 1024;
      const float* wq = p.in[I_WMQ] + (size_t)l * 1048576; const float* wk = p.in[I_WMK] + (size_t)l * 1048576;
      const float* wv = p.in[I_WMV] + (size_t)l * 1048576; const float* wo = p.in[I_WMO] + (size_t)l * 1048576;
      tconv(WT + WE_MQ, 1024, 1024, 1024, rot, [=](int k, int n) { return nx[k] * wq[(size_t)k * 1024 + n] * XSCALE; });
      tconv(WT + WE_MK, 1024, 1024, 1024, rot, [=](int k, int n) { return nm[k] * wk[(size_t)k * 1024 + n]; });
      tconv(WT + WE_MV, 1024, 1024, 1024, rot, [=](int k, int n) { return nm[k] * wv[(size_t)k * 1024 + n]; });
      tconv(WT + WE_MO, 1024, 1024, 1024, rot, [=](int k, int n) { return wo[(size_t)k * 1024 + n]; });
    }
  }
}

__device__ __forceinline__ void phase_prep(KPR p, int l) {
  const int G = gridDim.x, tid = tidx(), wid = tid >> 6, lane = tid & 63;
  const int gw = blockIdx.x * 8 + wid, nw = G * 8;
  const u16* PROJ = (const u16*)(p.ws + W_PROJ);
  u16* CQB = (u16*)(p.ws + W_CQB); u16* A2 = (u16*)(p.ws + W_A2);
  float* RB = (float*)(p.ws + W_RB); float* KB = (float*)(p.ws + W_KB); float* VB = (float*)(p.ws + W_VB); float* KKB = (float*)(p.ws + W_KKB);
  u16* KP = (u16*)(p.ws + W_KP); u16* KS = (u16*)(p.ws + W_KS); u16* VTP = (u16*)(p.ws + W_VTP); u16* VTS = (u16*)(p.ws + W_VTS);
  const float2* RT = (const float2*)(p.ws + W_ROPE);
  const float* kvn = p.in[I_KVN] + l * 128; const float* mu = p.in[I_MU] + l * DSH; const float* kkw = p.in[I_KK] + l * 512;
  for (int g = gw; g < T; g += nw) {
    const u16* pr = PROJ + (size_t)g * DINP;
    const bool isP = g < TP;
    int b, t, pos, tlen;
    if (isP) { b = g >> 12; t = g & 4095; pos = t; tlen = 4096; } else { int gg = g - TP; b = gg >> 6; t = gg & 63; pos = 2048 + t; tlen = 64; }
    {
      uint2 w = *(const uint2*)(pr + lane * 4);
      float v0 = bf2f(w.x & 0xffff), v1 = bf2f(w.x >> 16), v2 = bf2f(w.y & 0xffff), v3 = bf2f(w.y >> 16);
      float ss = wave_sum(v0 * v0 + v1 * v1 + v2 * v2 + v3 * v3);
      float rs = rsqrtf(ss * (1.f / 256.f) + 1e-6f);
      uint2 o; o.x = pack2(v0 * rs, v1 * rs); o.y = pack2(v2 * rs, v3 * rs);
      *(uint2*)(CQB + (size_t)g * 256 + lane * 4) = o;
    }
    {
      unsigned w = *(const unsigned*)(pr + 256 + lane * 2);
      float v0 = bf2f(w & 0xffff), v1 = bf2f(w >> 16);
      float ss = wave_sum(v0 * v0 + v1 * v1);
      float rs = rsqrtf(ss * (1.f / 128.f) + 1e-6f);
      int c = lane * 2;
      v0 = v0 * rs * kvn[c]; v1 = v1 * rs * kvn[c + 1];
      float* of = isP ? p.out + OO_CKVP + ((size_t)(l * 4 + b) * 4096 + t) * 128 : p.out + OO_CKVS + ((size_t)(l * 32 + b) * 64 + t) * 128;
      *(float2*)(of + c) = make_float2(v0, v1);
      u16* kr = isP ? KP + ((size_t)b * 4096 + t) * 160 : KS + ((size_t)b * 2112 + 2048 + t) * 160;
      *(unsigned*)(kr + c) = pack2(v0, v1);
      if (isP) { VTP[((size_t)b * 128 + c) * 4096 + t] = f2bf(v0); VTP[((size_t)b * 128 + c + 1) * 4096 + t] = f2bf(v1); }
      else { VTS[((size_t)b * 128 + c) * 2112 + 2048 + t] = f2bf(v0); VTS[((size_t)b * 128 + c + 1) * 2112 + 2048 + t] = f2bf(v1); }
      if (lane < 16) {
        float x1 = bf2f(pr[384 + lane]), x2 = bf2f(pr[400 + lane]);
        float2 cs = RT[pos * 16 + lane];
        float o1 = x1 * cs.x - x2 * cs.y, o2 = x1 * cs.y + x2 * cs.x;
        float* okr = isP ? p.out + OO_KRP + ((size_t)(l * 4 + b) * 4096 + t) * 32 : p.out + OO_KRS + ((size_t)(l * 32 + b) * 64 + t) * 32;
        okr[lane] = o1; okr[lane + 16] = o2;
        kr[128 + lane] = f2bf(o1); kr[144 + lane] = f2bf(o2);
      }
    }
    {
      const u16* pb = pr + 416;
      const u16* pp = pr - DINP + 416;
      const float* sh0 = p.in[I_SSH] + (size_t)(l * 32 + b) * DSH;
      const bool last = (t == tlen - 1);
      float* osh = isP ? p.out + OO_SHP + (size_t)(l * 4 + b) * DSH : p.out + OO_SHS + (size_t)(l * 32 + b) * DSH;
#pragma unroll
      for (int it = 0; it < 4; ++it) {
        const int c = it * 64 + lane;
        if (c < 224) {
          const int e = c * 8;
          uint4 w = *(const uint4*)(pb + e);
          float pv[8] = {bf2f(w.x & 0xffff), bf2f(w.x >> 16), bf2f(w.y & 0xffff), bf2f(w.y >> 16), bf2f(w.z & 0xffff), bf2f(w.z >> 16), bf2f(w.w & 0xffff), bf2f(w.w >> 16)};
          float pq[8];
          if (t > 0) {
            uint4 q = *(const uint4*)(pp + e);
            pq[0] = bf2f(q.x & 0xffff); pq[1] = bf2f(q.x >> 16); pq[2] = bf2f(q.y & 0xffff); pq[3] = bf2f(q.y >> 16);
            pq[4] = bf2f(q.z & 0xffff); pq[5] = bf2f(q.z >> 16); pq[6] = bf2f(q.w & 0xffff); pq[7] = bf2f(q.w >> 16);
          } else if (!isP) {
            float4 q0 = *(const float4*)(sh0 + e), q1 = *(const float4*)(sh0 + e + 4);
            pq[0] = q0.x; pq[1] = q0.y; pq[2] = q0.z; pq[3] = q0.w; pq[4] = q1.x; pq[5] = q1.y; pq[6] = q1.z; pq[7] = q1.w;
          } else {
#pragma unroll
            for (int j = 0; j < 8; ++j) pq[j] = 0.f;
          }
          float4 m0 = *(const float4*)(mu + e), m1 = *(const float4*)(mu + e + 4);
          float mm[8] = {m0.x, m0.y, m0.z, m0.w, m1.x, m1.y, m1.z, m1.w};
          float xs[8];
#pragma unroll
          for (int j = 0; j < 8; ++j) xs[j] = pv[j] + mm[j] * (pq[j] - pv[j]);
          if (last) { *(float4*)(osh + e) = make_float4(pv[0], pv[1], pv[2], pv[3]); *(float4*)(osh + e + 4) = make_float4(pv[4], pv[5], pv[6], pv[7]); }
          if (it == 0) {
            float* o = RB + (size_t)g * 512 + e;
            *(float4*)o = make_float4(xs[0], xs[1], xs[2], xs[3]); *(float4*)(o + 4) = make_float4(xs[4], xs[5], xs[6], xs[7]);
          } else if (it == 1) {
            const int cc = e - 512;
            float* o = KB + (size_t)g * 512 + cc;
            *(float4*)o = make_float4(xs[0], xs[1], xs[2], xs[3]); *(float4*)(o + 4) = make_float4(xs[4], xs[5], xs[6], xs[7]);
            float4 k0 = *(const float4*)(kkw + cc), k1 = *(const float4*)(kkw + cc + 4);
            float kk[8] = {xs[0] * k0.x, xs[1] * k0.y, xs[2] * k0.z, xs[3] * k0.w, xs[4] * k1.x, xs[5] * k1.y, xs[6] * k1.z, xs[7] * k1.w};
            float ss = 0.f;
#pragma unroll
            for (int j = 0; j < 8; ++j) ss += kk[j] * kk[j];
            ss = dpp_sum8(ss);
            float rn = rsqrtf(ss + 1e-12f);
            float* o2 = KKB + (size_t)g * 512 + cc;
            *(float4*)o2 = make_float4(kk[0] * rn, kk[1] * rn, kk[2] * rn, kk[3] * rn); *(float4*)(o2 + 4) = make_float4(kk[4] * rn, kk[5] * rn, kk[6] * rn, kk[7] * rn);
          } else if (it == 2) {
            float* o = VB + (size_t)g * 512 + (e - 1024);
            *(float4*)o = make_float4(xs[0], xs[1], xs[2], xs[3]); *(float4*)(o + 4) = make_float4(xs[4], xs[5], xs[6], xs[7]);
          } else {
            const int cc = e - 1536;
            float y[8];
#pragma unroll
            for (int j = 0; j < 8; ++j) y[j] = cc < 64 ? tanhf(xs[j]) : (cc < 128 ? xs[j] : sigmoidf_(xs[j]));
            uint4 o; o.x = pack2(y[0], y[1]); o.y = pack2(y[2], y[3]); o.z = pack2(y[4], y[5]); o.w = pack2(y[6], y[7]);
            *(uint4*)(A2 + (size_t)g * 256 + cc) = o;
          }
        }
      }
    }
  }
}

__device__ __forceinline__ void conv_caches(KPR p, int l, int vb, int nvb) {
  const int tid = tidx();
  u16* KS = (u16*)(p.ws + W_KS); u16* VTS = (u16*)(p.ws + W_VTS);
  {
    const float* cckv = p.in[I_CCKV] + (size_t)l * 32 * 2048 * 128;
    const float* ckr = p.in[I_CKR] + (size_t)l * 32 * 2048 * 32;
    for (int idx = vb * NTHR + tid; idx < 32 * 2048 * 20; idx += nvb * NTHR) {
      int rowi = idx / 20, ch = idx % 20;
      int b = rowi >> 11, t = rowi & 2047;
      const float* s = ch < 16 ? cckv + (size_t)rowi * 128 + ch * 8 : ckr + (size_t)rowi * 32 + (ch - 16) * 8;
      float4 a = *(const float4*)s, c = *(const float4*)(s + 4);
      uint4 o; o.x = pack2(a.x, a.y); o.y = pack2(a.z, a.w); o.z = pack2(c.x, c.y); o.w = pack2(c.z, c.w);
      *(uint4*)(KS + ((size_t)b * 2112 + t) * 160 + ch * 8) = o;
    }
    tconv_v(VTS, 2112, 4096, 2048, vb, nvb, [=](int k, int n) { return cckv[((size_t)(n >> 7) * 2048 + k) * 128 + (n & 127)]; });
    const float* cmk = p.in[I_CMK] + (size_t)l * 32 * 256 * 1024;
    const float* cmv = p.in[I_CMV] + (size_t)l * 32 * 256 * 1024;
    u16* MKS = (u16*)(p.ws + W_MKS); u16* MVTS = (u16*)(p.ws + W_MVTS);
    for (int idx = vb * NTHR + tid; idx < 32 * 4 * 256 * 32; idx += nvb * NTHR) {
      int d8 = idx & 31, m = (idx >> 5) & 255, h = (idx >> 13) & 3, b = idx >> 15;
      const float* s = cmk + ((size_t)(b * 256 + m) * 4 + h) * 256 + d8 * 8;
      float4 a = *(const float4*)s, c = *(const float4*)(s + 4);
      uint4 o; o.x = pack2(a.x, a.y); o.y = pack2(a.z, a.w); o.z = pack2(c.x, c.y); o.w = pack2(c.z, c.w);
      *(uint4*)(MKS + (size_t)idx * 8) = o;
    }
    tconv_v(MVTS, 256, 32768, 256, vb, nvb, [=](int k, int n) { return cmv[((size_t)((n >> 10) * 256 + k) * 4 + ((n >> 8) & 3)) * 256 + (n & 255)]; });
  }
}

__device__ __forceinline__ void mla_sub(KPR p, int b, int c, int half) {
  const u16* QB = (const u16*)(p.ws + W_QB); u16* AO = (u16*)(p.ws + W_AO);
  size_t tok = (size_t)b * 4096 + c * 64 + half * 32;
  attn_item<160, 128, 8>(QB + tok * 1280, 160, 256, (const u16*)(p.ws + W_KP) + (size_t)b * 4096 * 160, 160,
                         (const u16*)(p.ws + W_VTP) + (size_t)b * 128 * 4096, 4096, (c + 1) * 64, AO + tok * 1536, 1536);
}
__device__ __forceinline__ void phase_mix(KPR p, int l, int mode = 0) {
  extern __shared__ __attribute__((aligned(16))) char smem[];
  int* sItem = (int*)(smem + SMEM_ITEM);
  int* cnt = (int*)(p.ws + W_CNT) + l + mode * 8;
  for (;;) {
    __syncthreads();
    if (threadIdx.x == 0) *sItem = atomicAdd(cnt, 1);
    __syncthreads();
    int it = *sItem;
    if (it >= 608) break;
    if (mode == 1 && it >= 32 && it < 352) continue;
    if (mode == 2 && (it < 32 || it >= 352)) continue;
    if (it < 32) {
      int b = it >> 3, h = it & 7;
      cseq_item(p, b * 4096, h, 64, (b * 8 + h) * 64, nullptr, p.out + OO_WKVP + ((size_t)(l * 4 + b) * 8 + h) * 4096);
    } else if (it < 288) {
      int k = it - 32; int b = k >> 6, pr = (k >> 1) & 31, half = k & 1;
      mla_sub(p, b, 63 - pr, half);
      mla_sub(p, b, pr, half);
    } else if (it < 352) {
      int k = it - 288; int b = k >> 1, half = k & 1;
      const u16* QB = (const u16*)(p.ws + W_QB); u16* AO = (u16*)(p.ws + W_AO);
      size_t tok = (size_t)TP + b * 64 + half * 32;
      attn_item<160, 128, 8>(QB + tok * 1280, 160, 256, (const u16*)(p.ws + W_KS) + (size_t)b * 2112 * 160, 160,
                             (const u16*)(p.ws + W_VTS) + (size_t)b * 128 * 2112, 2112, 2112, AO + tok * 1536, 1536);
    } else {
      int k = it - 352; int b = k >> 3, h = k & 7;
      cseq_item(p, TP + b * 64, h, 1, 2048 + k, p.in[I_SWKV] + ((size_t)(l * 32 + b) * 8 + h) * 4096,
                p.out + OO_WKVS + ((size_t)(l * 32 + b) * 8 + h) * 4096);
    }
  }
}

__device__ __forceinline__ void xattn_item(KPR p, int l, int it) {
  const u16* QX = (const u16*)(p.ws + W_QX); u16* XO = (u16*)(p.ws + W_XO);
  if (it < 256) {
    int b = it >> 6, h = (it >> 4) & 3, qt = it & 15;
    size_t tok = (size_t)b * 4096 + qt * 256;
    for (int hv = 0; hv < 2; ++hv)
      attn_item<256, 128, 1>(QX + tok * 1024 + h * 256, 1024, 256, (const u16*)(p.ws + W_MKP) + (size_t)((l * 4 + b) * 4 + h) * 65536, 256,
                             (const u16*)(p.ws + W_MVTP) + (size_t)((l * 4 + b) * 4 + h) * 65536 + hv * 128 * 256, 256, 256, XO + tok * 1024 + h * 256 + hv * 128, 1024);
  } else {
    int k = it - 256; int b = k >> 2, h = k & 3;
    size_t tok = (size_t)TP + b * 64;
    for (int hv = 0; hv < 2; ++hv)
      attn_item<256, 128, 1>(QX + tok * 1024 + h * 256, 1024, 64, (const u16*)(p.ws + W_MKS) + (size_t)(b * 4 + h) * 65536, 256,
                             (const u16*)(p.ws + W_MVTS) + (size_t)(b * 4 + h) * 65536 + hv * 128 * 256, 256, 256, XO + tok * 1024 + h * 256 + hv * 128, 1024);
  }
}

constexpr int CH_NST = 10;
__device__ __forceinline__ void phase_chain(KPR p, int ci) {
  extern __shared__ __attribute__((aligned(16))) char smem[];
  int* sItem = (int*)(smem + SMEM_ITEM);
  int* CT = (int*)(p.ws + W_CNT);
  int* q = CT + 3800 + ci; int* xa = CT + 72 + ci; int* oa = CT + 80 + ci;
  int* cnt = CT + 128 + ci * CH_NST * 72;
  int* stamp = CT + 4096 + ci * CH_NST * 72;
  int* G = CT + 8000 + ci; int* xast = CT + 8010 + ci; int* oast = CT + 8020 + ci;
  int lastG = 0;
  const bool hasTail = ci >= 1, hasHead = ci < NL;
  const int lt = ci - 1, lh = ci;
  const int e0 = hasTail ? 288 : 0, e1 = e0 + (hasTail ? 288 : 0), e2 = e1 + (hasTail ? 384 : 0), e3 = e2 + (hasTail ? 288 : 0),
            e4 = e3 + (hasTail ? 1584 : 0), e5 = e4 + (hasTail ? 288 : 0), e6 = e5 + (hasHead ? 1584 : 0), e7 = e6 + (hasHead ? 288 : 0),
            e8 = e7 + (hasHead ? 224 : 0), e9 = e8 + (hasHead ? 648 : 0);
  float* X = (float*)(p.ws + W_X); u16* XB = (u16*)(p.ws + W_XB); float* SSQ = (float*)(p.ws + W_SSQ); u16* ACT = (u16*)(p.ws + W_ACT);
  for (;;) {
    __syncthreads();
    const int tid = tidx();
    if (tid == 0) {
      const int grp = blockIdx.x & 7;
      const int it = atomicAdd(q + grp * 8, 1) * 8 + grp;
      if (it < e9) {
        int st, idx;
        if (it < e0) { st = 0; idx = it; } else if (it < e1) { st = 1; idx = it - e0; } else if (it < e2) { st = 2; idx = it - e1; }
        else if (it < e3) { st = 3; idx = it - e2; } else if (it < e4) { st = 4; idx = it - e3; } else if (it < e5) { st = 5; idx = it - e4; }
        else if (it < e6) { st = 6; idx = it - e5; } else if (it < e7) { st = 7; idx = it - e6; } else if (it < e8) { st = 8; idx = it - e7; }
        else { st = 9; idx = it - e8; }
        int pm = 0, pn = 0;
        if (st == 2) pm = idx < 256 ? ((idx >> 6) * 16 + (idx & 15)) : (64 + ((idx - 256) >> 4));
        else if (st != 8) tile_map(idx, 72, (st == 4 || st == 6) ? 22 : (st == 9 ? 9 : 4), pm, pn);
        const int* c1 = nullptr; const int* c2 = nullptr;
        switch (st) {
          case 1: c1 = stamp + 0 * 72 + pm; break;
          case 2: c1 = stamp + 1 * 72 + pm; break;
          case 3: c1 = stamp + 2 * 72 + pm; break;
          case 4: c1 = stamp + 3 * 72 + pm; c2 = xast; break;
          case 5: c1 = stamp + 4 * 72 + pm; break;
          case 6: if (hasTail) c1 = stamp + 5 * 72 + pm; break;
          case 7: c1 = stamp + 6 * 72 + pm; break;
          case 8: if (hasTail) c1 = xast; break;
          case 9: c1 = stamp + 7 * 72 + pm; if (hasTail) c2 = oast; break;
          default: break;
        }
        int s1 = 0, s2 = 0;
        if (c1) while ((s1 = __hip_atomic_load(c1, __ATOMIC_RELAXED, __HIP_MEMORY_SCOPE_AGENT)) == 0) __builtin_amdgcn_s_sleep(4);
        if (c2) while ((s2 = __hip_atomic_load(c2, __ATOMIC_RELAXED, __HIP_MEMORY_SCOPE_AGENT)) == 0) __builtin_amdgcn_s_sleep(4);
        if ((s1 > s2 ? s1 : s2) >= lastG) {
          const int g = __hip_atomic_load(G, __ATOMIC_RELAXED, __HIP_MEMORY_SCOPE_AGENT);
          __threadfence();
          lastG = g;
        }
        sItem[1] = st; sItem[2] = idx; sItem[3] = pm; sItem[4] = pn;
      }
      sItem[0] = it;
    }
    __syncthreads();
    if (sItem[0] >= e9) break;
    const int st = sItem[1], idx = sItem[2], pm = sItem[3], pn = sItem[4];
    const u16* WTt = (const u16*)(p.ws + W_WT) + (size_t)(lt < 0 ? 0 : lt) * WE_LAYER;
    const u16* WTh = (const u16*)(p.ws + W_WT) + (size_t)(lh >= NL ? 0 : lh) * WE_LAYER;
    switch (st) {
      case 0: gemm_tile((const u16*)(p.ws + W_AO), WTt + WE_OUT, 1536, pm, pn, EpiRes{X, XB, SSQ, 1.0f}); break;
      case 1: gemm_tile(XB, WTt + WE_MQ, 1024, pm, pn, EpiScaleBf{SSQ, (u16*)(p.ws + W_QX), 1024}); break;
      case 2: xattn_item(p, lt, idx); break;
      case 3: gemm_tile((const u16*)(p.ws + W_XO), WTt + WE_MO, 1024, pm, pn, EpiRes{X, XB, SSQ, 1.0f}); break;
      case 4: gemm_tile(XB, WTt + WE_GU2, 1024, pm, pn, EpiGU{SSQ, ACT}); break;
      case 5: gemm_tile(ACT, WTt + WE_D2, DFF, pm, pn, EpiRes{X, XB, SSQ, 0.5f}); break;
      case 6: gemm_tile(XB, WTh + WE_GU1, 1024, pm, pn, EpiGU{SSQ, ACT}); break;
      case 7: gemm_tile(ACT, WTh + WE_D1, DFF, pm, pn, EpiRes{X, XB, SSQ, 0.5f}); break;
      case 8: conv_caches(p, lh, idx, 224); break;
      default: gemm_tile(XB, WTh + WE_IN, 1024, pm, pn, EpiScaleBf{SSQ, (u16*)(p.ws + W_PROJ), DINP}); break;
    }
    asm volatile("s_waitcnt vmcnt(0)" ::: "memory");
    __syncthreads();
    if (tidx() == 0) {
      __threadfence();
      atomicAdd(G, 1);
      const int full = (st == 4 || st == 6) ? 22 : (st == 9 ? 9 : (st == 2 ? (pm < 64 ? 4 : 16) : 4));
      if (atomicAdd(cnt + st * 72 + pm, 1) + 1 == full)
        __hip_atomic_store(stamp + st * 72 + pm, __hip_atomic_load(G, __ATOMIC_RELAXED, __HIP_MEMORY_SCOPE_AGENT), __ATOMIC_RELAXED, __HIP_MEMORY_SCOPE_AGENT);
      if (st == 2 && atomicAdd(xa, 1) + 1 == 384)
        __hip_atomic_store(xast, __hip_atomic_load(G, __ATOMIC_RELAXED, __HIP_MEMORY_SCOPE_AGENT), __ATOMIC_RELAXED, __HIP_MEMORY_SCOPE_AGENT);
      if (st == 0 && atomicAdd(oa, 1) + 1 == 288)
        __hip_atomic_store(oast, __hip_atomic_load(G, __ATOMIC_RELAXED, __HIP_MEMORY_SCOPE_AGENT), __ATOMIC_RELAXED, __HIP_MEMORY_SCOPE_AGENT);
    }
  }
}

__device__ __forceinline__ void phase_final(KPR p) {
  const int tid = tidx(), wid = tid >> 6, lane = tid & 63;
  const float* X = (const float*)(p.ws + W_X); const float* fn = p.in[I_FN];
  for (int g = blockIdx.x * 8 + wid; g < T; g += gridDim.x * 8) {
    float4 v[4]; float ss = 0.f;
#pragma unroll
    for (int i = 0; i < 4; ++i) { v[i] = *(const float4*)(X + (size_t)g * 1024 + i * 256 + lane * 4); ss += v[i].x * v[i].x + v[i].y * v[i].y + v[i].z * v[i].z + v[i].w * v[i].w; }
    ss = wave_sum(ss);
    float rs = rsqrtf(ss * (1.f / 1024.f) + 1e-6f);
#pragma unroll
    for (int i = 0; i < 4; ++i) {
      float4 gn = *(const float4*)(fn + i * 256 + lane * 4);
      *(float4*)(p.out + OO_Y + (size_t)g * 1024 + i * 256 + lane * 4) = make_float4(v[i].x * rs * gn.x, v[i].y * rs * gn.y, v[i].z * rs * gn.z, v[i].w * rs * gn.w);
    }
  }
}

constexpr int NPL = 6;
constexpr int N_PHASES = 3 + NPL * NL + 1;

__device__ __forceinline__ void run_phase(KPR p, int ph) {
  if (ph == 0) { phase_init(p); return; }
  if (ph == 1) {
    for (int l = 0; l < NL; ++l) {
      const u16* WT = (const u16*)(p.ws + W_WT) + (size_t)l * WE_LAYER;
      gemm_phase((const u16*)(p.ws + W_MB), WT + WE_MK, 1024, 4, 4, (2 * l) * 16,
                 EpiMem<false>{p.out + OO_MKP + (size_t)l * 1048576, (u16*)(p.ws + W_MKP) + (size_t)l * 16 * 65536});
      gemm_phase((const u16*)(p.ws + W_MB), WT + WE_MV, 1024, 4, 4, (2 * l + 1) * 16,
                 EpiMem<true>{p.out + OO_MVP + (size_t)l * 1048576, (u16*)(p.ws + W_MVTP) + (size_t)l * 16 * 65536});
    }
    return;
  }
  if (ph == 2) { phase_chain(p, 0); return; }
  if (ph == N_PHASES - 1) { phase_final(p); return; }
  const int l = (ph - 3) / NPL, s = (ph - 3) % NPL;
  const u16* WT = (const u16*)(p.ws + W_WT) + (size_t)l * WE_LAYER;
  switch (s) {
    case 0: phase_prep(p, l); break;
    case 1:
      gemm_phase((const u16*)(p.ws + W_CQB), WT + WE_Q, 256, 72, 5, 0, EpiQ{(u16*)(p.ws + W_QB), (const float2*)(p.ws + W_ROPE)});
      gemm_phase((const u16*)(p.ws + W_A2), WT + WE_RW, 256, 72, 6, 360,
                 EpiRW{p.in[I_W0] + l * 512, p.in[I_A0] + l * 512, p.in[I_KA] + l * 512, p.ws});
      break;
    case 2: phase_cprep(p); break;
    case 3: phase_mix(p, l, 0); break;
    case 4: phase_yfin(p, l); break;
    default: phase_chain(p, l + 1); break;
  }
}

__global__ void __launch_bounds__(NTHR) mega(Params p) {
  cg::grid_group grid = cg::this_grid();
  for (int ph = p.ph_lo; ph < p.ph_hi; ++ph) {
    const __attribute__((address_space(4))) Params* q = (const __attribute__((address_space(4))) Params*)__builtin_amdgcn_kernarg_segment_ptr();
    asm volatile("" : "+s"(q));
    run_phase(*q, ph);
    if (ph + 1 < p.ph_hi) grid.sync();
  }
}

extern "C" void kernel_launch(void* const* d_in, const int* in_sizes, int n_in, void* d_out, int out_size, void* d_ws,
                              size_t ws_size, hipStream_t stream) {
  static int grid = 0;
  if (grid == 0) {
    if (n_in != N_IN || (size_t)out_size != OO_END || ws_size < W_END) {
      fprintf(stderr, "kernel_launch: unexpected shapes n_in=%d out=%d ws=%zu (need %zu)\n", n_in, out_size, ws_size, (size_t)W_END);
      grid = -1; return;
    }
    int dev = 0, cus = 0, per_cu = 0;
    hipGetDevice(&dev);
    hipDeviceGetAttribute(&cus, hipDeviceAttributeMultiprocessorCount, dev);
    hipFuncSetAttribute((const void*)mega, hipFuncAttributeMaxDynamicSharedMemorySize, SMEM_BYTES);
    hipOccupancyMaxActiveBlocksPerMultiprocessor(&per_cu, (const void*)mega, NTHR, SMEM_BYTES);
    if (per_cu < 1) { fprintf(stderr, "kernel_launch: occupancy query says %d blocks/CU\n", per_cu); per_cu = 1; }
    (void)hipGetLastError();
    grid = cus;
  }
  if (grid < 0) return;
  Params p{};
  for (int i = 0; i < N_IN; ++i) p.in[i] = (const float*)d_in[i];
  p.out = (float*)d_out; p.ws = (char*)d_ws;
#if N_LAUNCH_PER_PHASE
  for (int ph = 0; ph < N_PHASES; ++ph) {
    p.ph_lo = ph; p.ph_hi = ph + 1;
    void* args[] = {&p};
    hipError_t e = hipLaunchCooperativeKernel((const void*)mega, dim3(grid), dim3(NTHR), args, SMEM_BYTES, stream);
    if (e != hipSuccess) { fprintf(stderr, "launch failed: %s\n", hipGetErrorString(e)); break; }
  }
#else
  p.ph_lo = 0; p.ph_hi = N_PHASES;
  void* args[] = {&p};
  hipError_t e = hipLaunchCooperativeKernel((const void*)mega, dim3(grid), dim3(NTHR), args, SMEM_BYTES, stream);
  if (e != hipSuccess) fprintf(stderr, "cooperative launch failed: %s (grid %d)\n", hipGetErrorString(e), grid);
#endif
}
```

Baseline: 10.52 ms.

## Add custom grid barrier, prefetch chain items, transpose V via LDS, drop bf16 split

Replaces most cooperative grid syncs with a hierarchical atomic barrier on control words that are zeroed by a host memset before launch. The chain scheduler now prefetches its next work item and uses acquire/release fences instead of full threadfences. The V transpose in the prep phase is staged through LDS so it can issue coalesced 16-byte stores. Several cprep matmuls drop the three-pass bf16 split to a single bf16 MFMA, which lowers precision. The mix-phase work list is rebalanced and tanh is replaced with an exp-based form. Probe-only replay paths are also added but are compiled out by default.

```diff
diff --git a/kernel.hip b/kernel.hip
--- a/kernel.hip
+++ b/kernel.hip
@@ -11,6 +11,12 @@
 
 #ifndef REP_WHICH
 #define REP_WHICH 0
+#endif
+#ifndef PROBE_REP
+#define PROBE_REP 0
+#endif
+#ifndef PROBE_MASK
+#define PROBE_MASK 0x3ff
 #endif
 #ifndef N_LAUNCH_PER_PHASE
 #define N_LAUNCH_PER_PHASE 0
@@ -67,7 +73,7 @@
 constexpr size_t W_MB = W_MVTS + al256((size_t)128 * 65536 * 2);
 constexpr size_t W_ROPE = W_MB + al256((size_t)1024 * 1024 * 2);
 constexpr size_t W_CNT = W_ROPE + al256((size_t)4096 * 16 * 8);
-constexpr size_t W_YB = W_CNT + 32768;
+constexpr size_t W_YB = W_CNT + 65536;
 constexpr size_t W_CQ = W_YB + al256((size_t)T * 512 * 4);
 constexpr size_t W_WT = W_CQ + al256((size_t)2304 * 4096 * 4);
 constexpr size_t W_CRR = W_PROJ + al256((size_t)T * 1536 * 2);
@@ -602,7 +608,7 @@
   }
   hi = H.v; lo = Lo.v;
 }
-template <int AM, int AK, int BKS, int BN>
+template <int AM, int AK, int BKS, int BN, bool SPLIT = true>
 __device__ __forceinline__ void mm64(const float* A, const float* B, f32x4 (&acc)[2], int m0, int n0, int lane) {
   const int lr = lane & 15, lq = lane >> 4;
 #pragma unroll
@@ -616,7 +622,9 @@
 #pragma unroll
       for (int j = 0; j < 8; ++j) a[j] = A[(m0 + lr) * AM + (k0 + j) * AK];
     }
-    bf16x8 ah, al; split8(a, ah, al);
+    bf16x8 ah, al;
+    if (SPLIT) split8(a, ah, al);
+    else { union { bf16x8 v; unsigned u[4]; } H; for (int j = 0; j < 4; ++j) H.u[j] = pack2(a[2 * j], a[2 * j + 1]); ah = H.v; al = H.v; }
 #pragma unroll
     for (int nt = 0; nt < 2; ++nt) {
       const int n = n0 + nt * 16 + lr;
@@ -628,10 +636,17 @@
 #pragma unroll
         for (int j = 0; j < 8; ++j) b[j] = B[(k0 + j) * BKS + n * BN];
       }
-      bf16x8 bh, bl; split8(b, bh, bl);
-      acc[nt] = __builtin_amdgcn_mfma_f32_16x16x32_bf16(ah, bh, acc[nt], 0, 0, 0);
-      acc[nt] = __builtin_amdgcn_mfma_f32_16x16x32_bf16(ah, bl, acc[nt], 0, 0, 0);
-      acc[nt] = __builtin_amdgcn_mfma_f32_16x16x32_bf16(al, bh, acc[nt], 0, 0, 0);
+      if (SPLIT) {
+        bf16x8 bh, bl; split8(b, bh, bl);
+        acc[nt] = __builtin_amdgcn_mfma_f32_16x16x32_bf16(ah, bh, acc[nt], 0, 0, 0);
+        acc[nt] = __builtin_amdgcn_mfma_f32_16x16x32_bf16(ah, bl, acc[nt], 0, 0, 0);
+        acc[nt] = __builtin_amdgcn_mfma_f32_16x16x32_bf16(al, bh, acc[nt], 0, 0, 0);
+      } else {
+        union { bf16x8 v; unsigned u[4]; } Bh;
+#pragma unroll
+        for (int j = 0; j < 4; ++j) Bh.u[j] = pack2(b[2 * j], b[2 * j + 1]);
+        acc[nt] = __builtin_amdgcn_mfma_f32_16x16x32_bf16(ah, Bh.v, acc[nt], 0, 0, 0);
+      }
     }
   }
 }
@@ -709,9 +724,9 @@
   MM_ZERO(acc); mm64<LS, 1, LS, 1>(B0, B6, acc, m0, n0, lane);
   MM_FOREACH(acc, { B7[m * LS + n] = val; });
   __syncthreads();
-  MM_ZERO(acc); mm64<LS, 1, 1, LS>(B2, B4, acc, m0, n0, lane);
+  MM_ZERO(acc); mm64<LS, 1, 1, LS, false>(B2, B4, acc, m0, n0, lane);
   {
-    f32x4 acc2[2]; MM_ZERO(acc2); mm64<LS, 1, 1, LS>(B3, B4, acc2, m0, n0, lane);
+    f32x4 acc2[2]; MM_ZERO(acc2); mm64<LS, 1, 1, LS, false>(B3, B4, acc2, m0, n0, lane);
     __syncthreads();
     MM_FOREACH(acc, { B0[m * LS + n] = m <= n ? val : 0.f; });
     MM_FOREACH(acc2, { B1[m * LS + n] = m <= n ? val : 0.f; });
@@ -719,9 +734,9 @@
   __syncthreads();
   {
     u16* RRT = (u16*)(p.ws + W_CRR) + (size_t)cid * 4096;
-    MM_ZERO(acc); mm64<1, LS, 1, LS>(B0, B5, acc, m0, n0, lane);
+    MM_ZERO(acc); mm64<1, LS, 1, LS, false>(B0, B5, acc, m0, n0, lane);
     MM_FOREACH(acc, { RRT[m * 64 + n] = f2bf(val + B4[m * LS + n]); });
-    MM_ZERO(acc); mm64<LS, 1, LS, 1>(B7, B0, acc, m0, n0, lane);
+    MM_ZERO(acc); mm64<LS, 1, LS, 1, false>(B7, B0, acc, m0, n0, lane);
     MM_FOREACH(acc, { B6[m * LS + n] = val + B1[m * LS + n]; });
   }
   __syncthreads();
@@ -738,18 +753,18 @@
   __syncthreads();
   {
     float* YB = (float*)(p.ws + W_YB) + h * 64;
-    MM_ZERO(acc); mm64<1, LS, LS, 1>(B6, B4, acc, m0, n0, lane);
+    MM_ZERO(acc); mm64<1, LS, LS, 1, false>(B6, B4, acc, m0, n0, lane);
     MM_FOREACH(acc, { YB[(size_t)(grow0 + m) * 512 + n] = val; });
     u16* PT = (u16*)(p.ws + W_CPT) + (size_t)cid * 4096;
-    MM_ZERO(acc); mm64<1, LS, 1, LS>(B2, B5, acc, m0, n0, lane);
+    MM_ZERO(acc); mm64<1, LS, 1, LS, false>(B2, B5, acc, m0, n0, lane);
     MM_FOREACH(acc, { PT[m * 64 + n] = f2bf(val + (m == n ? wC[m] : 0.f)); });
-    MM_ZERO(acc); mm64<LS, 1, LS, 1>(B7, B2, acc, m0, n0, lane);
+    MM_ZERO(acc); mm64<LS, 1, LS, 1, false>(B7, B2, acc, m0, n0, lane);
     MM_FOREACH(acc, { B0[m * LS + n] = val + B3[m * LS + n]; });
   }
   __syncthreads();
   {
     float* CQ = (float*)(p.ws + W_CQ) + (size_t)cid * 4096;
-    MM_ZERO(acc); mm64<1, LS, LS, 1>(B4, B0, acc, m0, n0, lane);
+    MM_ZERO(acc); mm64<1, LS, LS, 1, false>(B4, B0, acc, m0, n0, lane);
     MM_FOREACH(acc, { CQ[m * 64 + n] = val; });
   }
 }
@@ -846,7 +861,6 @@
 __device__ __forceinline__ void phase_init(KPR p) {
   const int G = gridDim.x, tid = tidx(), wid = tid >> 6, lane = tid & 63;
   const int gw = blockIdx.x * 8 + wid, nw = G * 8;
-  if (blockIdx.x == 0) for (int i = tid; i < 8192; i += NTHR) ((int*)(p.ws + W_CNT))[i] = 0;
   {
     float* X = (float*)(p.ws + W_X); u16* XB = (u16*)(p.ws + W_XB); float* SSQ = (float*)(p.ws + W_SSQ);
     for (int g = gw; g < T; g += nw) {
@@ -967,15 +981,19 @@
 }
 
 __device__ __forceinline__ void phase_prep(KPR p, int l) {
-  const int G = gridDim.x, tid = tidx(), wid = tid >> 6, lane = tid & 63;
-  const int gw = blockIdx.x * 8 + wid, nw = G * 8;
+  extern __shared__ __attribute__((aligned(16))) char smem[];
+  u16* sv = (u16*)smem;
+  const int tid = tidx(), wid = tid >> 6, lane = tid & 63;
   const u16* PROJ = (const u16*)(p.ws + W_PROJ);
   u16* CQB = (u16*)(p.ws + W_CQB); u16* A2 = (u16*)(p.ws + W_A2);
   float* RB = (float*)(p.ws + W_RB); float* KB = (float*)(p.ws + W_KB); float* VB = (float*)(p.ws + W_VB); float* KKB = (float*)(p.ws + W_KKB);
   u16* KP = (u16*)(p.ws + W_KP); u16* KS = (u16*)(p.ws + W_KS); u16* VTP = (u16*)(p.ws + W_VTP); u16* VTS = (u16*)(p.ws + W_VTS);
   const float2* RT = (const float2*)(p.ws + W_ROPE);
   const float* kvn = p.in[I_KVN] + l * 128; const float* mu = p.in[I_MU] + l * DSH; const float* kkw = p.in[I_KK] + l * 512;
-  for (int g = gw; g < T; g += nw) {
+  for (int chunk = blockIdx.x; chunk < T / 72; chunk += gridDim.x) {
+  __syncthreads();
+  for (int ri = 0; ri < 9; ++ri) {
+    const int rl = wid * 9 + ri, g = chunk * 72 + rl;
     const u16* pr = PROJ + (size_t)g * DINP;
     const bool isP = g < TP;
     int b, t, pos, tlen;
@@ -999,8 +1017,7 @@
       *(float2*)(of + c) = make_float2(v0, v1);
       u16* kr = isP ? KP + ((size_t)b * 4096 + t) * 160 : KS + ((size_t)b * 2112 + 2048 + t) * 160;
       *(unsigned*)(kr + c) = pack2(v0, v1);
-      if (isP) { VTP[((size_t)b * 128 + c) * 4096 + t] = f2bf(v0); VTP[((size_t)b * 128 + c + 1) * 4096 + t] = f2bf(v1); }
-      else { VTS[((size_t)b * 128 + c) * 2112 + 2048 + t] = f2bf(v0); VTS[((size_t)b * 128 + c + 1) * 2112 + 2048 + t] = f2bf(v1); }
+      *(unsigned*)(sv + rl * 128 + c) = pack2(v0, v1);
       if (lane < 16) {
         float x1 = bf2f(pr[384 + lane]), x2 = bf2f(pr[400 + lane]);
         float2 cs = RT[pos * 16 + lane];
@@ -1064,13 +1081,25 @@
             const int cc = e - 1536;
             float y[8];
 #pragma unroll
-            for (int j = 0; j < 8; ++j) y[j] = cc < 64 ? tanhf(xs[j]) : (cc < 128 ? xs[j] : sigmoidf_(xs[j]));
+            for (int j = 0; j < 8; ++j) y[j] = cc < 64 ? (1.f - 2.f / (1.f + __expf(2.f * xs[j]))) : (cc < 128 ? xs[j] : sigmoidf_(xs[j]));
             uint4 o; o.x = pack2(y[0], y[1]); o.y = pack2(y[2], y[3]); o.z = pack2(y[4], y[5]); o.w = pack2(y[6], y[7]);
             *(uint4*)(A2 + (size_t)g * 256 + cc) = o;
           }
         }
       }
     }
+  }
+  __syncthreads();
+  for (int idx = tid; idx < 128 * 9; idx += NTHR) {
+    const int d = idx & 127, rl0 = (idx >> 7) * 8, g = chunk * 72 + rl0;
+    unsigned w[4];
+#pragma unroll
+    for (int j = 0; j < 4; ++j) w[j] = (unsigned)sv[(rl0 + 2 * j) * 128 + d] | ((unsigned)sv[(rl0 + 2 * j + 1) * 128 + d] << 16);
+    u16* dst;
+    if (g < TP) dst = VTP + ((size_t)(g >> 12) * 128 + d) * 4096 + (g & 4095);
+    else { const int gg = g - TP; dst = VTS + ((size_t)(gg >> 6) * 128 + d) * 2112 + 2048 + (gg & 63); }
+    *(uint4*)dst = make_uint4(w[0], w[1], w[2], w[3]);
+  }
   }
 }
 
@@ -1118,24 +1147,26 @@
     if (threadIdx.x == 0) *sItem = atomicAdd(cnt, 1);
     __syncthreads();
     int it = *sItem;
-    if (it >= 608) break;
-    if (mode == 1 && it >= 32 && it < 352) continue;
-    if (mode == 2 && (it < 32 || it >= 352)) continue;
+    if (it >= 864) break;
+    if (mode == 2 && (it < 32 || it >= 608)) continue;
     if (it < 32) {
       int b = it >> 3, h = it & 7;
       cseq_item(p, b * 4096, h, 64, (b * 8 + h) * 64, nullptr, p.out + OO_WKVP + ((size_t)(l * 4 + b) * 8 + h) * 4096);
-    } else if (it < 288) {
-      int k = it - 32; int b = k >> 6, pr = (k >> 1) & 31, half = k & 1;
-      mla_sub(p, b, 63 - pr, half);
-      mla_sub(p, b, pr, half);
-    } else if (it < 352) {
-      int k = it - 288; int b = k >> 1, half = k & 1;
-      const u16* QB = (const u16*)(p.ws + W_QB); u16* AO = (u16*)(p.ws + W_AO);
-      size_t tok = (size_t)TP + b * 64 + half * 32;
-      attn_item<160, 128, 8>(QB + tok * 1280, 160, 256, (const u16*)(p.ws + W_KS) + (size_t)b * 2112 * 160, 160,
-                             (const u16*)(p.ws + W_VTS) + (size_t)b * 128 * 2112, 2112, 2112, AO + tok * 1536, 1536);
+    } else if (it < 608) {
+      int k = it - 32;
+      if (k >= 248 && k < 312) {
+        int j = k - 248; int b = j >> 1, half = j & 1;
+        const u16* QB = (const u16*)(p.ws + W_QB); u16* AO = (u16*)(p.ws + W_AO);
+        size_t tok = (size_t)TP + b * 64 + half * 32;
+        attn_item<160, 128, 8>(QB + tok * 1280, 160, 256, (const u16*)(p.ws + W_KS) + (size_t)b * 2112 * 160, 160,
+                               (const u16*)(p.ws + W_VTS) + (size_t)b * 128 * 2112, 2112, 2112, AO + tok * 1536, 1536);
+      } else {
+        if (k >= 312) k -= 64;
+        int c = 63 - (k >> 3), b = (k >> 1) & 3, half = k & 1;
+        mla_sub(p, b, c, half);
+      }
     } else {
-      int k = it - 352; int b = k >> 3, h = k & 7;
+      int k = it - 608; int b = k >> 3, h = k & 7;
       cseq_item(p, TP + b * 64, h, 1, 2048 + k, p.in[I_SWKV] + ((size_t)(l * 32 + b) * 8 + h) * 4096,
                 p.out + OO_WKVS + ((size_t)(l * 32 + b) * 8 + h) * 4096);
     }
@@ -1160,10 +1191,11 @@
 }
 
 constexpr int CH_NST = 10;
-__device__ __forceinline__ void phase_chain(KPR p, int ci) {
+__device__ __forceinline__ void phase_chain(KPR p, int ci, int dup = 0) {
   extern __shared__ __attribute__((aligned(16))) char smem[];
   int* sItem = (int*)(smem + SMEM_ITEM);
-  int* CT = (int*)(p.ws + W_CNT);
+  int* CT = (int*)(p.ws + W_CNT) + dup * 8192;
+  const float rc = dup ? 0.f : 1.f;
   int* q = CT + 3800 + ci; int* xa = CT + 72 + ci; int* oa = CT + 80 + ci;
   int* cnt = CT + 128 + ci * CH_NST * 72;
   int* stamp = CT + 4096 + ci * CH_NST * 72;
@@ -1175,12 +1207,13 @@
             e4 = e3 + (hasTail ? 1584 : 0), e5 = e4 + (hasTail ? 288 : 0), e6 = e5 + (hasHead ? 1584 : 0), e7 = e6 + (hasHead ? 288 : 0),
             e8 = e7 + (hasHead ? 224 : 0), e9 = e8 + (hasHead ? 648 : 0);
   float* X = (float*)(p.ws + W_X); u16* XB = (u16*)(p.ws + W_XB); float* SSQ = (float*)(p.ws + W_SSQ); u16* ACT = (u16*)(p.ws + W_ACT);
+  const int grp = blockIdx.x & 7;
+  int nxt = 0;
+  if (tidx() == 0) nxt = atomicAdd(q + grp * 8, 1) * 8 + grp;
   for (;;) {
-    __syncthreads();
     const int tid = tidx();
     if (tid == 0) {
-      const int grp = blockIdx.x & 7;
-      const int it = atomicAdd(q + grp * 8, 1) * 8 + grp;
+      const int it = nxt;
       if (it < e9) {
         int st, idx;
         if (it < e0) { st = 0; idx = it; } else if (it < e1) { st = 1; idx = it - e0; } else if (it < e2) { st = 2; idx = it - e1; }
@@ -1203,12 +1236,14 @@
           case 9: c1 = stamp + 7 * 72 + pm; if (hasTail) c2 = oast; break;
           default: break;
         }
+        if (dup) { c1 = nullptr; c2 = nullptr; }
         int s1 = 0, s2 = 0;
         if (c1) while ((s1 = __hip_atomic_load(c1, __ATOMIC_RELAXED, __HIP_MEMORY_SCOPE_AGENT)) == 0) __builtin_amdgcn_s_sleep(4);
         if (c2) while ((s2 = __hip_atomic_load(c2, __ATOMIC_RELAXED, __HIP_MEMORY_SCOPE_AGENT)) == 0) __builtin_amdgcn_s_sleep(4);
         if ((s1 > s2 ? s1 : s2) >= lastG) {
           const int g = __hip_atomic_load(G, __ATOMIC_RELAXED, __HIP_MEMORY_SCOPE_AGENT);
-          __threadfence();
+          __builtin_amdgcn_fence(__ATOMIC_ACQUIRE, "agent");
+          asm volatile("s_waitcnt vmcnt(0)" ::: "memory");
           lastG = g;
         }
         sItem[1] = st; sItem[2] = idx; sItem[3] = pm; sItem[4] = pn;
@@ -1218,24 +1253,27 @@
     __syncthreads();
     if (sItem[0] >= e9) break;
     const int st = sItem[1], idx = sItem[2], pm = sItem[3], pn = sItem[4];
+    if (tid == 0) nxt = atomicAdd(q + grp * 8, 1) * 8 + grp;
+    if (dup && !((PROBE_MASK >> st) & 1)) { __syncthreads(); continue; }
     const u16* WTt = (const u16*)(p.ws + W_WT) + (size_t)(lt < 0 ? 0 : lt) * WE_LAYER;
     const u16* WTh = (const u16*)(p.ws + W_WT) + (size_t)(lh >= NL ? 0 : lh) * WE_LAYER;
     switch (st) {
-      case 0: gemm_tile((const u16*)(p.ws + W_AO), WTt + WE_OUT, 1536, pm, pn, EpiRes{X, XB, SSQ, 1.0f}); break;
+      case 0: gemm_tile((const u16*)(p.ws + W_AO), WTt + WE_OUT, 1536, pm, pn, EpiRes{X, XB, SSQ, rc}); break;
       case 1: gemm_tile(XB, WTt + WE_MQ, 1024, pm, pn, EpiScaleBf{SSQ, (u16*)(p.ws + W_QX), 1024}); break;
       case 2: xattn_item(p, lt, idx); break;
-      case 3: gemm_tile((const u16*)(p.ws + W_XO), WTt + WE_MO, 1024, pm, pn, EpiRes{X, XB, SSQ, 1.0f}); break;
+      case 3: gemm_tile((const u16*)(p.ws + W_XO), WTt + WE_MO, 1024, pm, pn, EpiRes{X, XB, SSQ, rc}); break;
       case 4: gemm_tile(XB, WTt + WE_GU2, 1024, pm, pn, EpiGU{SSQ, ACT}); break;
-      case 5: gemm_tile(ACT, WTt + WE_D2, DFF, pm, pn, EpiRes{X, XB, SSQ, 0.5f}); break;
+      case 5: gemm_tile(ACT, WTt + WE_D2, DFF, pm, pn, EpiRes{X, XB, SSQ, 0.5f * rc}); break;
       case 6: gemm_tile(XB, WTh + WE_GU1, 1024, pm, pn, EpiGU{SSQ, ACT}); break;
-      case 7: gemm_tile(ACT, WTh + WE_D1, DFF, pm, pn, EpiRes{X, XB, SSQ, 0.5f}); break;
+      case 7: gemm_tile(ACT, WTh + WE_D1, DFF, pm, pn, EpiRes{X, XB, SSQ, 0.5f * rc}); break;
       case 8: conv_caches(p, lh, idx, 224); break;
       default: gemm_tile(XB, WTh + WE_IN, 1024, pm, pn, EpiScaleBf{SSQ, (u16*)(p.ws + W_PROJ), DINP}); break;
     }
     asm volatile("s_waitcnt vmcnt(0)" ::: "memory");
     __syncthreads();
-    if (tidx() == 0) {
-      __threadfence();
+    if (tidx() == 64) {
+      __builtin_amdgcn_fence(__ATOMIC_RELEASE, "agent");
+      asm volatile("s_waitcnt vmcnt(0)" ::: "memory");
       atomicAdd(G, 1);
       const int full = (st == 4 || st == 6) ? 22 : (st == 9 ? 9 : (st == 2 ? (pm < 64 ? 4 : 16) : 4));
       if (atomicAdd(cnt + st * 72 + pm, 1) + 1 == full)
@@ -1280,22 +1318,39 @@
     }
     return;
   }
-  if (ph == 2) { phase_chain(p, 0); return; }
-  if (ph == N_PHASES - 1) { phase_final(p); return; }
+  if (ph == 2) { phase_chain(p, 0); if (PROBE_REP & 1) { cg::this_grid().sync(); phase_chain(p, 0, 1); } return; }
+  if (ph == N_PHASES - 1) { if (PROBE_REP & 64) for (int i = 0; i < 40; ++i) cg::this_grid().sync(); phase_final(p); return; }
   const int l = (ph - 3) / NPL, s = (ph - 3) % NPL;
   const u16* WT = (const u16*)(p.ws + W_WT) + (size_t)l * WE_LAYER;
   switch (s) {
-    case 0: phase_prep(p, l); break;
+    case 0: phase_prep(p, l); if (PROBE_REP & 2) { cg::this_grid().sync(); phase_prep(p, l); } break;
     case 1:
       gemm_phase((const u16*)(p.ws + W_CQB), WT + WE_Q, 256, 72, 5, 0, EpiQ{(u16*)(p.ws + W_QB), (const float2*)(p.ws + W_ROPE)});
       gemm_phase((const u16*)(p.ws + W_A2), WT + WE_RW, 256, 72, 6, 360,
                  EpiRW{p.in[I_W0] + l * 512, p.in[I_A0] + l * 512, p.in[I_KA] + l * 512, p.ws});
       break;
-    case 2: phase_cprep(p); break;
-    case 3: phase_mix(p, l, 0); break;
-    case 4: phase_yfin(p, l); break;
-    default: phase_chain(p, l + 1); break;
-  }
+    case 2: phase_cprep(p); if (PROBE_REP & 8) { cg::this_grid().sync(); phase_cprep(p); } break;
+    case 3: phase_mix(p, l, 0); if (PROBE_REP & 16) { cg::this_grid().sync(); phase_mix(p, l, 2); } break;
+    case 4: phase_yfin(p, l); if (PROBE_REP & 32) { cg::this_grid().sync(); phase_yfin(p, l); } break;
+    default: phase_chain(p, l + 1); if (PROBE_REP & 1) { cg::this_grid().sync(); phase_chain(p, l + 1, 1); } break;
+  }
+}
+
+__device__ __forceinline__ void grid_barrier(int* CT, int gen) {
+  asm volatile("s_waitcnt vmcnt(0)" ::: "memory");
+  __syncthreads();
+  if (tidx() == 0) {
+    __builtin_amdgcn_fence(__ATOMIC_RELEASE, "agent");
+    asm volatile("s_waitcnt vmcnt(0)" ::: "memory");
+    int* grpc = CT + 15000 + (blockIdx.x & 7) * 32;
+    int* glob = CT + 15000 + 8 * 32;
+    const int per = gridDim.x >> 3;
+    if (atomicAdd(grpc, 1) + 1 == per * (gen + 1)) atomicAdd(glob, 1);
+    while (__hip_atomic_load(glob, __ATOMIC_RELAXED, __HIP_MEMORY_SCOPE_AGENT) < 8 * (gen + 1)) __builtin_amdgcn_s_sleep(1);
+    __builtin_amdgcn_fence(__ATOMIC_ACQUIRE, "agent");
+    asm volatile("s_waitcnt vmcnt(0)" ::: "memory");
+  }
+  __syncthreads();
 }
 
 __global__ void __launch_bounds__(NTHR) mega(Params p) {
@@ -1304,7 +1359,10 @@
     const __attribute__((address_space(4))) Params* q = (const __attribute__((address_space(4))) Params*)__builtin_amdgcn_kernarg_segment_ptr();
     asm volatile("" : "+s"(q));
     run_phase(*q, ph);
-    if (ph + 1 < p.ph_hi) grid.sync();
+    if (ph + 1 < p.ph_hi) {
+      if (ph == p.ph_lo) grid.sync();
+      else grid_barrier((int*)(q->ws + W_CNT), ph - p.ph_lo - 1);
+    }
   }
 }
 
@@ -1326,6 +1384,7 @@
     grid = cus;
   }
   if (grid < 0) return;
+  if (hipMemsetAsync((char*)d_ws + W_CNT, 0, 65536, stream) != hipSuccess) { fprintf(stderr, "kernel_launch: memset of control words failed\n"); return; }
   Params p{};
   for (int i = 0; i < N_IN; ++i) p.in[i] = (const float*)d_in[i];
   p.out = (float*)d_out; p.ws = (char*)d_ws;
```

New measurement: 9.493 ms. 1.11x faster.
